# Kernel optimization log

Measured on AMD Instinct MI355X. Metric: run time of the kernel, lower is better.

Reference implementation:

```python
"""Hybrid parallel-branch decoder trunk (Griffin-style gated merge of four causal token mixers).

Inputs: x (BATCH, SEQ, D_MODEL) float32 plus per-layer stacked weights (leading DEPTH axis)
and one relative-position bias table shared by all layers.
Output: (BATCH, SEQ, D_MODEL).

Per layer:
  h = RMSNorm(x)
  z = h @ W_in   (single combined projection; columns partitioned among the mixers and the gates)
  A: chunked causal gMLP spatial gating      u * (tril(W_s) LN(v) + b)   over chunks of 128
  B: short gated conv                         B * conv3(C * x_in)
  C: dilated sliding-window attention, (window, dilation) = (128,1),(512,4),(2048,16),
     keys gathered by stride, T5 relative bias, groups mixed by softmax denominators
  D: multi-scale trailing mean pooling (2,4,8,16) minus identity, per-group linear, per-channel scale
  each branch -> D_MODEL, merged by per-channel sigmoid gates, one output projection, residual
  h2 = RMSNorm(x); x = x + relu(h2 W1)^2 W2
final RMSNorm.
"""
import math
import jax
import jax.numpy as jnp
from jax import lax

D_MODEL = 1024
BATCH = 8
SEQ = 2048
DEPTH = 2

W_A = 256
A_GROUPS = 4
CHUNK = 128
W_B = 256
CONV_WIDTH = 3
DILATION_PATTERNS = ((128, 1), (512, 4), (2048, 16))
C_GROUPS = 3
C_HEADS_PER_GROUP = 4
C_HEADS = C_GROUPS * C_HEADS_PER_GROUP
C_HEAD_DIM = 64
W_C_QKV = C_HEADS * C_HEAD_DIM
W_C = C_HEADS_PER_GROUP * C_HEAD_DIM
POOL_WINDOWS = (2, 4, 8, 16)
POOL_GROUPS = 4
W_D = 256
D_GROUP = W_D // POOL_GROUPS
N_BRANCH = 4
D_FF = 4 * D_MODEL
N_BUCKETS = 32
MAX_DISTANCE = 2048
EPS = 1e-6

IN_SPLITS = (W_A, W_A, W_B, W_B, W_B, W_C_QKV, W_C_QKV, W_C_QKV, W_D, N_BRANCH * D_MODEL)
D_IN = sum(IN_SPLITS)


def rmsnorm(x, g):
    x32 = x.astype(jnp.float32)
    y = x32 * lax.rsqrt(jnp.mean(jnp.square(x32), axis=-1, keepdims=True) + EPS)
    return y.astype(x.dtype) * g


def layernorm(x, g, b):
    x32 = x.astype(jnp.float32)
    mu = jnp.mean(x32, axis=-1, keepdims=True)
    var = jnp.mean(jnp.square(x32 - mu), axis=-1, keepdims=True)
    return ((x32 - mu) * lax.rsqrt(var + EPS)).astype(x.dtype) * g + b


def gmlp_spatial_gate(u, v, ln_g, ln_b, w_s, b_s):
    B, S, _ = v.shape
    u = jax.nn.gelu(u)
    v = layernorm(jax.nn.gelu(v), ln_g, ln_b)
    vc = v.reshape(B, S // CHUNK, CHUNK, A_GROUPS, W_A // A_GROUPS)
    causal = jnp.tril(jnp.ones((CHUNK, CHUNK), dtype=bool))
    w = jnp.where(causal[None], w_s, jnp.zeros_like(w_s))
    sv = jnp.einsum('gts,bcsgd->bctgd', w, vc) + b_s.T[None, None, :, :, None]
    return u * sv.reshape(B, S, W_A)


def causal_short_conv(z, w):
    S = z.shape[1]
    zp = jnp.pad(z, ((0, 0), (CONV_WIDTH - 1, 0), (0, 0)))
    y = w[0] * zp[:, 0:S]
    for j in range(1, CONV_WIDTH):
        y = y + w[j] * zp[:, j:j + S]
    return y


def t5_causal_bucket(dist):
    max_exact = N_BUCKETS // 2
    d_f = jnp.maximum(dist, 1).astype(jnp.float32)
    large = max_exact + (jnp.log(d_f / max_exact) / math.log(MAX_DISTANCE / max_exact)
                         * (N_BUCKETS - max_exact)).astype(jnp.int32)
    large = jnp.minimum(large, N_BUCKETS - 1)
    return jnp.where(dist < max_exact, dist, large)


def dilated_window_attention(q, k, v, bias_table, window, dil):
    """Causal dilated window attention: query t attends keys t, t-d, ..., t-window.
    q,k,v: (B,S,H,Dh); bias_table: (N_BUCKETS,H).
    Positions are regrouped by residue mod d, so the stride-d keys form a contiguous
    subsequence; a window of n = window/d steps is handled with banded blocks of n
    (current block + previous block). Returns normalised output (B,S,H,Dh) and
    log softmax denominator (B,S,H)."""
    B, S, H, Dh = q.shape
    n = window // dil
    Sp = -(-S // window) * window
    M = Sp // dil
    nb = M // n
    pad = ((0, 0), (0, Sp - S), (0, 0), (0, 0))

    def to_blocks(t):
        return jnp.pad(t, pad).reshape(B, nb, n, dil, H, Dh)

    def with_prev(t):
        prev = jnp.pad(t, ((0, 0), (1, 0), (0, 0), (0, 0), (0, 0), (0, 0)))[:, :nb]
        return jnp.concatenate([prev, t], axis=2)

    qb = to_blocks(q)
    kw = with_prev(to_blocks(k))
    vw = with_prev(to_blocks(v))
    s = jnp.einsum('bnqrhd,bnkrhd->bnrhqk', qb, kw).astype(jnp.float32) * (Dh ** -0.5)

    qi = jnp.arange(n)[:, None]
    ki = jnp.arange(2 * n)[None, :]
    delta = qi + n - ki
    band = (delta >= 0) & (delta <= n)
    blk = jnp.arange(nb)[:, None, None]
    valid = band[None] & ((blk > 0) | (ki >= n)[None])
    bias = bias_table[t5_causal_bucket(jnp.clip(delta, 0, None) * dil)]
    s = s + jnp.transpose(bias, (2, 0, 1)).astype(jnp.float32)[None, None, None]
    s = jnp.where(valid[None, :, None, None], s, -jnp.inf)
    m = jnp.max(s, axis=-1, keepdims=True)
    e = jnp.exp(s - m)
    den = jnp.sum(e, axis=-1, keepdims=True)
    o = jnp.einsum('bnrhqk,bnkrhd->bnqrhd', (e / den).astype(v.dtype), vw)
    lse = (m + jnp.log(den))[..., 0]
    o = o.reshape(B, Sp, H, Dh)[:, :S]
    lse = jnp.transpose(lse, (0, 1, 4, 2, 3)).reshape(B, Sp, H)[:, :S]
    return o, lse


def dilated_mixture(q, k, v, rel_bias):
    B, S, _ = q.shape
    shp = (B, S, C_GROUPS, C_HEADS_PER_GROUP, C_HEAD_DIM)
    q, k, v = q.reshape(shp), k.reshape(shp), v.reshape(shp)
    outs, lses = [], []
    for g, (window, dil) in enumerate(DILATION_PATTERNS):
        hs = slice(g * C_HEADS_PER_GROUP, (g + 1) * C_HEADS_PER_GROUP)
        o, lse = dilated_window_attention(q[:, :, g], k[:, :, g], v[:, :, g],
                                          rel_bias[:, hs], window, dil)
        outs.append(o)
        lses.append(lse)
    o = jnp.stack(outs, axis=2)
    alpha = jax.nn.softmax(jnp.stack(lses, axis=2), axis=2)
    out = jnp.einsum('bsgh,bsghd->bshd', alpha.astype(o.dtype), o)
    return out.reshape(B, S, W_C)


def multiscale_pool(z, w_pool, scale):
    B, S, _ = z.shape
    zg = z.reshape(B, S, POOL_GROUPS, D_GROUP).astype(jnp.float32)
    t = jnp.arange(S, dtype=jnp.float32)
    outs = []
    for gi, w in enumerate(POOL_WINDOWS):
        c = jnp.cumsum(zg[:, :, gi], axis=1)
        c_lag = jnp.pad(c, ((0, 0), (w, 0), (0, 0)))[:, :S]
        cnt = jnp.minimum(t + 1.0, float(w))
        outs.append((c - c_lag) / cnt[None, :, None])
    pooled = jnp.stack(outs, axis=2)
    y = (pooled - zg).astype(z.dtype)
    y = jnp.einsum('bsgd,gde->bsge', y, w_pool).reshape(B, S, W_D)
    return y * scale


def setup_inputs(seed: int = 0) -> dict:
    key = jax.random.key(seed)
    ks = jax.random.split(key, 21)
    L = DEPTH

    def nrm(k, shape, scale):
        return jax.random.normal(k, shape, jnp.float32) * scale

    return {
        "x": nrm(ks[0], (BATCH, SEQ, D_MODEL), 1.0),
        "norm_mix_g": 1.0 + nrm(ks[1], (L, D_MODEL), 0.05),
        "w_in": nrm(ks[2], (L, D_MODEL, D_IN), D_MODEL ** -0.5),
        "a_ln_g": 1.0 + nrm(ks[3], (L, W_A), 0.05),
        "a_ln_b": nrm(ks[4], (L, W_A), 0.02),
        "a_ws": nrm(ks[5], (L, A_GROUPS, CHUNK, CHUNK), CHUNK ** -0.5),
        "a_bs": 1.0 + nrm(ks[6], (L, A_GROUPS, CHUNK), 0.1),
        "w_a_out": nrm(ks[7], (L, W_A, D_MODEL), W_A ** -0.5),
        "b_conv": nrm(ks[8], (L, CONV_WIDTH, W_B), CONV_WIDTH ** -0.5),
        "w_b_out": nrm(ks[9], (L, W_B, D_MODEL), W_B ** -0.5),
        "rel_bias": nrm(ks[10], (N_BUCKETS, C_HEADS), 0.5),
        "w_c_out": nrm(ks[11], (L, W_C, D_MODEL), W_C ** -0.5),
        "d_w": nrm(ks[12], (L, POOL_GROUPS, D_GROUP, D_GROUP), D_GROUP ** -0.5),
        "d_scale": 1.0 + nrm(ks[13], (L, W_D), 0.1),
        "w_d_out": nrm(ks[14], (L, W_D, D_MODEL), W_D ** -0.5),
        "w_o": nrm(ks[15], (L, D_MODEL, D_MODEL), D_MODEL ** -0.5),
        "norm_ff_g": 1.0 + nrm(ks[16], (L, D_MODEL), 0.05),
        "w_ff1": nrm(ks[17], (L, D_MODEL, D_FF), D_MODEL ** -0.5),
        "w_ff2": nrm(ks[18], (L, D_FF, D_MODEL), D_FF ** -0.5),
        "final_g": 1.0 + nrm(ks[19], (D_MODEL,), 0.05),
    }


def reference(x, norm_mix_g, w_in, a_ln_g, a_ln_b, a_ws, a_bs, w_a_out, b_conv, w_b_out,
              rel_bias, w_c_out, d_w, d_scale, w_d_out, w_o, norm_ff_g, w_ff1, w_ff2, final_g):
    B, S, _ = x.shape
    split_at = [sum(IN_SPLITS[:i + 1]) for i in range(len(IN_SPLITS) - 1)]
    for l in range(DEPTH):
        h = rmsnorm(x, norm_mix_g[l])
        z = h @ w_in[l]
        a_u, a_v, b_b, b_c, b_x, c_q, c_k, c_v, d_z, gates = jnp.split(z, split_at, axis=-1)

        y_a = gmlp_spatial_gate(a_u, a_v, a_ln_g[l], a_ln_b[l], a_ws[l], a_bs[l]) @ w_a_out[l]
        y_b = (b_b * causal_short_conv(b_c * b_x, b_conv[l])) @ w_b_out[l]
        y_c = dilated_mixture(c_q, c_k, c_v, rel_bias) @ w_c_out[l]
        y_d = multiscale_pool(d_z, d_w[l], d_scale[l]) @ w_d_out[l]

        g = jax.nn.sigmoid(gates).reshape(B, S, N_BRANCH, D_MODEL)
        merged = (g[:, :, 0] * y_a + g[:, :, 1] * y_b
                  + g[:, :, 2] * y_c + g[:, :, 3] * y_d)
        x = x + merged @ w_o[l]

        h2 = rmsnorm(x, norm_ff_g[l])
        x = x + jnp.square(jax.nn.relu(h2 @ w_ff1[l])) @ w_ff2[l]
    return rmsnorm(x, final_g)
```

## Files before the change

kernel.hip:

```cpp
#include <hip/hip_runtime.h>
#include <stdint.h>
#include <stdio.h>

namespace C {
constexpr int D = 1024, NB = 8, S = 2048, T = NB * S, L = 2;
constexpr int DIN = 7936, DFF = 4096;
constexpr float EPS = 1e-6f;
constexpr size_t MiB = 1u << 20;
constexpr size_t WS_CTL = 0, CTL_ZERO_BYTES = 256 * 1024;
constexpr size_t WS_SSQ = 1 * MiB;
constexpr size_t WS_WSB = 2 * MiB;
constexpr size_t WS_WSUM = 2 * MiB + 196608;
constexpr size_t WS_DWT = 2 * MiB + 131072;
constexpr size_t WS_WIN = 3 * MiB;
constexpr size_t WS_WOUT = WS_WIN + 15 * MiB + MiB / 2;
constexpr size_t WS_WO = WS_WOUT + 2 * MiB;
constexpr size_t WS_W1 = WS_WO + 2 * MiB;
constexpr size_t WS_W2 = WS_W1 + 8 * MiB;
constexpr size_t WS_XB = 40 * MiB;
constexpr size_t WS_ZA = 72 * MiB;
constexpr size_t WS_ZB = 88 * MiB;
constexpr size_t WS_ZQKV = 112 * MiB;
constexpr size_t WS_ZD = 184 * MiB;
constexpr size_t WS_G = 192 * MiB;
constexpr size_t WS_MERGED = 72 * MiB;
constexpr size_t WS_PART = 112 * MiB;
constexpr size_t WS_H = 112 * MiB;
constexpr size_t WS_END = 256 * MiB;
constexpr int CW_PANEL = 32768;
constexpr int CW_GMAX = 2048;
constexpr int I8_N0 = 1280;
constexpr size_t OUT_W2T1 = 32 * MiB, OUT_XQ = 40 * MiB, OUT_WGQ = 56 * MiB, OUT_WSC = 56 * MiB + (size_t)7936 * 1024;
constexpr int CW_BAR = 4096;
constexpr int RING_BYTES = 131072, LDSCTL_OFF = RING_BYTES, MISC_OFF = LDSCTL_OFF + 320, RTAB_OFF = RING_BYTES + 1024  , CTAB_OFF = RING_BYTES + 2048  , XTAB_OFF = CTAB_OFF + 8192  , LDS_BYTES = CTAB_OFF + 16384;
}
#define LAS __attribute__((address_space(3)))
#define GAS __attribute__((address_space(1)))
__device__ __forceinline__ float bf2f(unsigned short v) { return __uint_as_float((unsigned)v << 16); }
__device__ __forceinline__ unsigned f2bf(float f) { unsigned u = __float_as_uint(f); return (u + 0x7fffu + ((u >> 16) & 1u)) >> 16; }
typedef float f32x2_t_ __attribute__((ext_vector_type(2))); typedef __bf16 bf16x2_t_ __attribute__((ext_vector_type(2)));
__device__ __forceinline__ unsigned pk2(float lo, float hi) { const f32x2_t_ v = {lo, hi}; const bf16x2_t_ b = __builtin_convertvector(v, bf16x2_t_); return __builtin_bit_cast(unsigned, b); }
__device__ __forceinline__ float sigmoidf_(float x) { return __builtin_amdgcn_rcpf(1.0f + __builtin_amdgcn_exp2f(-1.4426950408889634f * x)); }
__device__ __forceinline__ float gelu_tanh(float x) { const float u = 0.7978845608028654f * (x + 0.044715f * x * x * x); return x * sigmoidf_(2.0f * u); }
template <int X> __device__ __forceinline__ float swz_xor(float v) { return __int_as_float(__builtin_amdgcn_ds_swizzle(__float_as_int(v), 0x1F | (X << 10))); }
__device__ __forceinline__ float half_sum(float v) { const auto r = __builtin_amdgcn_permlane32_swap(__float_as_uint(v), __float_as_uint(v), false, false); return __uint_as_float(r[0]) + __uint_as_float(r[1]); }
__device__ __forceinline__ float half_max(float v) { const auto r = __builtin_amdgcn_permlane32_swap(__float_as_uint(v), __float_as_uint(v), false, false); return fmaxf(__uint_as_float(r[0]), __uint_as_float(r[1])); }
__device__ __forceinline__ float wave_sum(float v) { v += swz_xor<1>(v); v += swz_xor<2>(v); v += swz_xor<4>(v); v += swz_xor<8>(v); v += swz_xor<16>(v); return half_sum(v); }
__device__ __forceinline__ int t5_bucket(int dist) {
    if (dist < 16) return dist;
    int k = 16;
    k += dist >= 22; k += dist >= 30; k += dist >= 40; k += dist >= 54; k += dist >= 73; k += dist >= 99; k += dist >= 134; k += dist >= 182;
    k += dist >= 246; k += dist >= 332; k += dist >= 450; k += dist >= 609; k += dist >= 825; k += dist >= 1117; k += dist >= 1513;
    return k;
}
__device__ __forceinline__ float row_rstd16(const float* SSQ, int row) {
    typedef float f4 __attribute__((ext_vector_type(4)));
    const f4* p = (const f4*)(SSQ + (size_t)row * 16); const f4 a = p[0], b = p[1], c = p[2], d = p[3];
    const float s = ((a.x + a.y) + (a.z + a.w)) + ((b.x + b.y) + (b.z + b.w)) + ((c.x + c.y) + (c.z + c.w)) + ((d.x + d.y) + (d.z + d.w));
    return rsqrtf(s * (1.0f / C::D) + C::EPS);
}
namespace pg8 {
#define PG8_LAS __attribute__((address_space(3)))
typedef unsigned short bf16_t;
typedef short bf16x8 __attribute__((ext_vector_type(8)));
typedef float f32x4 __attribute__((ext_vector_type(4)));
typedef unsigned u32x4 __attribute__((ext_vector_type(4)));
typedef int i32x4 __attribute__((ext_vector_type(4)));
constexpr int WCS = 64, BJS = 32;
constexpr int BM = 256, BK = 64, HALF = 128, HTB = HALF * BK * 2  , STAGE_BYTES = 8 * HTB, NXCD = 8, WGM = 8;

__host__ __device__ __forceinline__ int lds_byte(int r, int c) { const int st = (r >> 4) * 2 + (c >> 5), rr = r & 15, cc = c & 31, ob = rr * 64 + cc * 2; return st * 1024 + (ob ^ (((ob >> 9) & 1) << 5)); }
__host__ __device__ __forceinline__ void stage_rc(int b, int& R, int& C) { const int st = b / 1024, sb = b % 1024, swz = sb ^ (((sb >> 9) & 1) << 5); R = (st >> 1) * 16 + swz / 64; C = (st & 1) * 32 + (swz % 64) / 2; }
__host__ __device__ __forceinline__ int perm32(int rho) { const int n = rho >> 4, i = rho & 15; return 8 * (i >> 2) + 4 * n + (i & 3); }

struct Unit { int pm, pn, ko; };
struct Gemm { const bf16_t* A; const bf16_t* Bt; int M, N, K, lda, ldb; };

struct StaticOrder {
    int nM, nN, nwg, G, c;
    __host__ __device__ void init(int M, int N, int G_, int c_) { nM = M / BM; nN = N / BM; nwg = nM * nN; G = G_; c = c_; }
    __host__ __device__ bool next(int i, Unit& u) const {
        const long L = (long)i * G + c; if (L >= nwg) return false;
        int wgid = (int)L; { const int q = nwg / NXCD, r = nwg % NXCD, xcd = wgid % NXCD, off = wgid / NXCD; wgid = (xcd < r ? xcd * (q + 1) : r * (q + 1) + (xcd - r) * q) + off; }
        const int nig = WGM * nN, gid = wgid / nig, fm = gid * WGM, gsz = (nM - fm) < WGM ? (nM - fm) : WGM;
        u.pm = fm + ((wgid % nig) % gsz); u.pn = (wgid % nig) / gsz; u.ko = 0; return true;
    }
    __device__ __forceinline__ void a_ready(const Unit&) const {}
    __device__ __forceinline__ void done(const Unit&) const {}
};
struct PartOrder {
    int pm, l0, nl, h0, cnt;
    __host__ __device__ void init(int c, int NL) { const int x = c % NXCD, off = c / NXCD, gq = off / WGM; pm = x * WGM + off % WGM;
        if (gq == 0) { l0 = 0; nl = 1; h0 = NL; cnt = 5; } else { l0 = 1 + 3 * (gq - 1); nl = 3; h0 = NL + 4 + 4 * (gq - 1); cnt = 7; } }
    __host__ __device__ int tile(int i) const { return i < nl ? l0 + i : h0 + (i - nl); }
    __host__ __device__ int slot(int pn, int NL) const { return pn < NL ? pn - l0 : nl + pn - h0; }
    __host__ __device__ bool next(int i, Unit& u) const { if (i >= cnt) return false; u.pm = pm; u.pn = tile(i); u.ko = 0; return true; }
    __device__ __forceinline__ void a_ready(const Unit&) const {}
    __device__ __forceinline__ void done(const Unit&) const {}
};

__device__ __forceinline__ unsigned cvt_pk_bf16(float lo, float hi) { unsigned r; asm volatile("v_cvt_pk_bf16_f32 %0, %1, %2" : "=v"(r) : "v"(lo), "v"(hi)); return r; }
typedef float f32x2 __attribute__((ext_vector_type(2)));
struct EpiInproj {
    static constexpr bool PERM = true, AFTER_DRAIN = false, I8 = false; static constexpr int NST = 16;
    const float* SSQ; bf16_t *za, *zb, *zqkv, *zd; unsigned char* g; const PG8_LAS float* rtab; int pm_tab; unsigned char* wsb;
    __device__ __forceinline__ void operator()(const f32x4 (&acc)[2][2][4][2], const Unit& u, int wr, int wc, int fr, int fq) const {
        const int row0 = u.pm * BM + wr * 64 + fr, pn = u.pn;
        bf16_t* base = za; int ldc = 512, colt = pn * 256, mode = 1;
        if (pn >= 15) { mode = 2; colt = (pn - 15) * 256; }
        else if (pn >= 14) { base = zd; ldc = 256; colt = 0; mode = 0; }
        else if (pn >= 5) { base = zqkv; ldc = 2304; colt = (pn - 5) * 256; mode = 0; }
        else if (pn >= 2) { base = zb; ldc = 768; colt = (pn - 2) * 256; mode = 0; }
        const int col0 = colt + wc * WCS + 8 * fq;
        const __amdgpu_buffer_rsrc_t wrs = __builtin_amdgcn_make_buffer_rsrc(wsb, 0, (int)C::WS_END, 0x00020000);
        const size_t boff = (size_t)((const unsigned char*)base - wsb), goff = (size_t)(g - wsb);
        const float qsc = (pn >= 5 && pn < 8) ? 0.18033688011112042f : 1.0f;
        float rs[8];
        if (u.pm == pm_tab) {
#pragma unroll
            for (int i = 0; i < 8; ++i) rs[i] = rtab[wr * 64 + fr + (i >> 2) * HALF + (i & 3) * 16];
        } else {
#pragma unroll
            for (int i = 0; i < 8; ++i) { const f32x4 t = *(const f32x4*)(SSQ + (size_t)(row0 + (i >> 2) * HALF + (i & 3) * 16) * 16 + fq * 4); rs[i] = (t[0] + t[1]) + (t[2] + t[3]); }
#pragma unroll
            for (int i = 0; i < 8; ++i) { float v = rs[i]; v += swz_xor<16>(v); v = half_sum(v); rs[i] = rsqrtf(v * (1.0f / C::D) + C::EPS); }
        }
#pragma unroll
        for (int ai = 0; ai < 2; ++ai)
#pragma unroll
            for (int m = 0; m < 4; ++m) {
                const int row = row0 + ai * HALF + m * 16; const float rstd = rs[ai * 4 + m] * qsc;
#pragma unroll
                for (int bj = 0; bj < 2; ++bj) {
                    f32x4 v0 = acc[ai][bj][m][0] * rstd, v1 = acc[ai][bj][m][1] * rstd;
                    if (mode == 2) {
                        unsigned lo = 0, hi = 0;
#pragma unroll
                        for (int e = 0; e < 4; ++e) { lo = __builtin_amdgcn_cvt_pk_u8_f32(__builtin_floorf(sigmoidf_(v0[e]) * 255.0f + 0.5f), e, lo); hi = __builtin_amdgcn_cvt_pk_u8_f32(__builtin_floorf(sigmoidf_(v1[e]) * 255.0f + 0.5f), e, hi); }
                        typedef unsigned u32x2 __attribute__((ext_vector_type(2)));
                        __builtin_amdgcn_raw_buffer_store_b64((u32x2){lo, hi}, wrs, (unsigned)(goff + (size_t)row * 4096 + col0 + bj * BJS), 0, 16);
                    } else {
                        if (mode == 1) {
#pragma unroll
                            for (int e = 0; e < 4; ++e) { v0[e] = gelu_tanh(v0[e]); v1[e] = gelu_tanh(v1[e]); }
                        }
                        u32x4 w; w.x = cvt_pk_bf16(v0[0], v0[1]); w.y = cvt_pk_bf16(v0[2], v0[3]); w.z = cvt_pk_bf16(v1[0], v1[1]); w.w = cvt_pk_bf16(v1[2], v1[3]);
                        __builtin_amdgcn_raw_buffer_store_b128(w, wrs, (unsigned)(boff + ((size_t)row * ldc + col0 + bj * BJS) * 2), 0, 16);
                    }
                }
            }
    }
};
struct EpiInprojI8 {
    static constexpr bool PERM = true, AFTER_DRAIN = false, I8 = true; static constexpr int NST = 16;
    bf16_t *za, *zb, *zqkv, *zd; unsigned char* g; const PG8_LAS float *ctab, *xtab; unsigned char* wsb; int pn_off, l0, nl, h0;
    __device__ __forceinline__ void operator()(const f32x4 (&acc)[2][2][4][2], const Unit& u, int wr, int wc, int fr, int fq) const {
        const int row0 = u.pm * BM + wr * 64 + fr, pn = u.pn + pn_off;
        bf16_t* base = za; int ldc = 512, colt = pn * 256, mode = 1;
        if (pn >= 15) { mode = 2; colt = (pn - 15) * 256; }
        else if (pn >= 14) { base = zd; ldc = 256; colt = 0; mode = 0; }
        else if (pn >= 5) { base = zqkv; ldc = 2304; colt = (pn - 5) * 256; mode = 0; }
        else if (pn >= 2) { base = zb; ldc = 768; colt = (pn - 2) * 256; mode = 0; }
        const int col0 = colt + wc * WCS + 8 * fq;
        const __amdgpu_buffer_rsrc_t wrs = __builtin_amdgcn_make_buffer_rsrc(wsb, 0, (int)C::WS_END, 0x00020000);
        const size_t boff = (size_t)((const unsigned char*)base - wsb), goff = (size_t)(g - wsb);
        const float qsc = (pn >= 5 && pn < 8) ? 0.18033688011112042f : 1.0f;
        float xs[8];
#pragma unroll
        for (int i = 0; i < 8; ++i) xs[i] = xtab[wr * 64 + fr + (i >> 2) * HALF + (i & 3) * 16];
#pragma unroll
        for (int bj = 0; bj < 2; ++bj) {
            const PG8_LAS float* cp = ctab + (u.pn < 10 ? u.pn - l0 : nl + u.pn - h0) * 256 + wc * WCS + 8 * fq + bj * BJS; const f32x4 cf0 = *(const PG8_LAS f32x4*)cp * qsc, cf1 = *(const PG8_LAS f32x4*)(cp + 4) * qsc;
#pragma unroll
            for (int ai = 0; ai < 2; ++ai)
#pragma unroll
                for (int m = 0; m < 4; ++m) {
                    const int row = row0 + ai * HALF + m * 16;
                    {
                    const i32x4 a0 = __builtin_bit_cast(i32x4, acc[ai][bj][m][0]), a1 = __builtin_bit_cast(i32x4, acc[ai][bj][m][1]);
                    const float xf = xs[ai * 4 + m]; f32x4 v0 = __builtin_convertvector(a0, f32x4) * (cf0 * xf), v1 = __builtin_convertvector(a1, f32x4) * (cf1 * xf);
                    if (mode == 2) {
                        unsigned lo = 0, hi = 0;
#pragma unroll
                        for (int e = 0; e < 4; ++e) { lo = __builtin_amdgcn_cvt_pk_u8_f32(__builtin_floorf(sigmoidf_(v0[e]) * 255.0f + 0.5f), e, lo); hi = __builtin_amdgcn_cvt_pk_u8_f32(__builtin_floorf(sigmoidf_(v1[e]) * 255.0f + 0.5f), e, hi); }
                        typedef unsigned u32x2 __attribute__((ext_vector_type(2)));
                        __builtin_amdgcn_raw_buffer_store_b64((u32x2){lo, hi}, wrs, (unsigned)(goff + (size_t)row * 4096 + col0 + bj * BJS), 0, 16);
                    } else {
                        if (mode == 1) {
#pragma unroll
                            for (int e = 0; e < 4; ++e) { v0[e] = gelu_tanh(v0[e]); v1[e] = gelu_tanh(v1[e]); }
                        }
                        u32x4 w; w.x = cvt_pk_bf16(v0[0], v0[1]); w.y = cvt_pk_bf16(v0[2], v0[3]); w.z = cvt_pk_bf16(v1[0], v1[1]); w.w = cvt_pk_bf16(v1[2], v1[3]);
                        __builtin_amdgcn_raw_buffer_store_b128(w, wrs, (unsigned)(boff + ((size_t)row * ldc + col0 + bj * BJS) * 2), 0, 16);
                    }
                    }
                }
        }
    }
};
struct EpiFF1 {
    static constexpr bool PERM = true, AFTER_DRAIN = false, I8 = false; static constexpr int NST = 16;
    const float* SSQ; bf16_t* H; const PG8_LAS float* rtab; int pm_tab;
    __device__ __forceinline__ void operator()(const f32x4 (&acc)[2][2][4][2], const Unit& u, int wr, int wc, int fr, int fq) const {
        const int row0 = u.pm * BM + wr * 64 + fr, col0 = u.pn * BM + wc * WCS + 8 * fq;
        const __amdgpu_buffer_rsrc_t hrs = __builtin_amdgcn_make_buffer_rsrc(H, 0, (int)((size_t)C::T * C::DFF * 2), 0x00020000);
        float rs[8];
        if (u.pm == pm_tab) {
#pragma unroll
            for (int i = 0; i < 8; ++i) rs[i] = rtab[wr * 64 + fr + (i >> 2) * HALF + (i & 3) * 16];
        } else {
#pragma unroll
            for (int i = 0; i < 8; ++i) { const f32x4 t = *(const f32x4*)(SSQ + (size_t)(row0 + (i >> 2) * HALF + (i & 3) * 16) * 16 + fq * 4); rs[i] = (t[0] + t[1]) + (t[2] + t[3]); }
#pragma unroll
            for (int i = 0; i < 8; ++i) { float v = rs[i]; v += swz_xor<16>(v); v = half_sum(v); rs[i] = rsqrtf(v * (1.0f / C::D) + C::EPS); }
        }
#pragma unroll
        for (int ai = 0; ai < 2; ++ai)
#pragma unroll
            for (int m = 0; m < 4; ++m) {
                const int row = row0 + ai * HALF + m * 16; const float rstd = rs[ai * 4 + m];
#pragma unroll
                for (int bj = 0; bj < 2; ++bj) {
                    f32x4 v0 = acc[ai][bj][m][0] * rstd, v1 = acc[ai][bj][m][1] * rstd;
#pragma unroll
                    for (int e = 0; e < 4; ++e) { const float a = fmaxf(v0[e], 0.f), b = fmaxf(v1[e], 0.f); v0[e] = a * a; v1[e] = b * b; }
                    u32x4 w; w.x = cvt_pk_bf16(v0[0], v0[1]); w.y = cvt_pk_bf16(v0[2], v0[3]); w.z = cvt_pk_bf16(v1[0], v1[1]); w.w = cvt_pk_bf16(v1[2], v1[3]);
                    __builtin_amdgcn_raw_buffer_store_b128(w, hrs, (unsigned)(((size_t)row * C::DFF + col0 + bj * BJS) * 2), 0, 16);
                }
            }
    }
};
struct EpiFF1I8 {
    static constexpr bool PERM = true, AFTER_DRAIN = false, I8 = true; static constexpr int NST = 16;
    bf16_t* H; const PG8_LAS float *ctab, *xtab;
    __device__ __forceinline__ void operator()(const f32x4 (&acc)[2][2][4][2], const Unit& u, int wr, int wc, int fr, int fq) const {
        const int row0 = u.pm * BM + wr * 64 + fr, col0 = u.pn * BM + wc * WCS + 8 * fq;
        const __amdgpu_buffer_rsrc_t hrs = __builtin_amdgcn_make_buffer_rsrc(H, 0, (int)((size_t)C::T * C::DFF * 2), 0x00020000);
        float xs[8];
#pragma unroll
        for (int i = 0; i < 8; ++i) xs[i] = xtab[wr * 64 + fr + (i >> 2) * HALF + (i & 3) * 16];
#pragma unroll
        for (int bj = 0; bj < 2; ++bj) {
            const PG8_LAS float* cp = ctab + (u.pn >> 2) * 256 + wc * WCS + 8 * fq + bj * BJS; const f32x4 cf0 = *(const PG8_LAS f32x4*)cp, cf1 = *(const PG8_LAS f32x4*)(cp + 4);
#pragma unroll
            for (int ai = 0; ai < 2; ++ai)
#pragma unroll
                for (int m = 0; m < 4; ++m) {
                    const int row = row0 + ai * HALF + m * 16;
                    const i32x4 a0 = __builtin_bit_cast(i32x4, acc[ai][bj][m][0]), a1 = __builtin_bit_cast(i32x4, acc[ai][bj][m][1]);
                    const float xf = xs[ai * 4 + m]; f32x4 v0 = __builtin_convertvector(a0, f32x4) * (cf0 * xf), v1 = __builtin_convertvector(a1, f32x4) * (cf1 * xf);
#pragma unroll
                    for (int e = 0; e < 4; ++e) { const float a = fmaxf(v0[e], 0.f), b = fmaxf(v1[e], 0.f); v0[e] = a * a; v1[e] = b * b; }
                    u32x4 w; w.x = cvt_pk_bf16(v0[0], v0[1]); w.y = cvt_pk_bf16(v0[2], v0[3]); w.z = cvt_pk_bf16(v1[0], v1[1]); w.w = cvt_pk_bf16(v1[2], v1[3]);
                    __builtin_amdgcn_raw_buffer_store_b128(w, hrs, (unsigned)(((size_t)row * C::DFF + col0 + bj * BJS) * 2), 0, 16);
                }
        }
    }
};
struct EpiResid {
    static constexpr bool PERM = true, AFTER_DRAIN = false, I8 = false; static constexpr int NST = 0;
    bf16_t* XB; float* SSQ;
    __device__ __forceinline__ void operator()(const f32x4 (&acc)[2][2][4][2], const Unit& u, int wr, int wc, int fr, int fq) const {
        const int row0 = u.pm * BM + wr * 64 + fr, col0 = u.pn * BM + wc * WCS + 8 * fq;
        u32x4 xv[2][4][2];
#pragma unroll
        for (int ai = 0; ai < 2; ++ai)
#pragma unroll
            for (int m = 0; m < 4; ++m)
#pragma unroll
                for (int bj = 0; bj < 2; ++bj) xv[ai][m][bj] = *(const u32x4*)(XB + (size_t)(row0 + ai * HALF + m * 16) * C::D + col0 + bj * BJS);
        asm volatile("" ::: "memory");
#pragma unroll
        for (int ai = 0; ai < 2; ++ai)
#pragma unroll
            for (int m = 0; m < 4; ++m) {
                const int row = row0 + ai * HALF + m * 16; float ss = 0.f;
#pragma unroll
                for (int bj = 0; bj < 2; ++bj) {
                    const u32x4 xr = xv[ai][m][bj]; u32x4 w;
#pragma unroll
                    for (int q = 0; q < 4; ++q) {
                        const f32x4& a = acc[ai][bj][m][q >> 1];
                        const float y0 = __uint_as_float(xr[q] << 16) + a[2 * (q & 1)], y1 = __uint_as_float(xr[q] & 0xffff0000u) + a[2 * (q & 1) + 1];
                        w[q] = cvt_pk_bf16(y0, y1);
                        const float r0 = __uint_as_float(w[q] << 16), r1 = __uint_as_float(w[q] & 0xffff0000u);
                        ss += r0 * r0 + r1 * r1;
                    }
                    *(u32x4*)(XB + (size_t)row * C::D + col0 + bj * BJS) = w;
                }
                ss += swz_xor<16>(ss); ss = half_sum(ss);
                if (fq == 0) SSQ[(size_t)row * 16 + u.pn * 4 + wc] = ss;
            }
    }
};
template <bool I8> __device__ __forceinline__ f32x4 mma16(bf16x8 b, bf16x8 a, f32x4 c) {
    if constexpr (I8) return __builtin_bit_cast(f32x4, __builtin_amdgcn_mfma_i32_16x16x64_i8(__builtin_bit_cast(i32x4, b), __builtin_bit_cast(i32x4, a), __builtin_bit_cast(i32x4, c), 0, 0, 0));
    else return __builtin_amdgcn_mfma_f32_16x16x32_bf16(b, a, c, 0, 0, 0);
}
template <class Epi, class Sched, bool ALIGN_EPI = false, bool SP2 = false>
__device__ __forceinline__ void gemm_phase(PG8_LAS unsigned char* lds, const Gemm g, const Sched& S, const Epi& E, const int wid_in) {
    int lane; asm volatile("v_mbcnt_lo_u32_b32 %0, -1, 0\n\tv_mbcnt_hi_u32_b32 %0, -1, %0" : "=v"(lane));
    const int wid = wid_in, tid = wid * 64 + lane, wr = wid >> 2, wc = wid & 3, fr = lane & 15, fq = lane >> 4;
    const int K = g.K, nt = K / BK;
    unsigned voffA[2], voffB[2];
#pragma unroll
    for (int i = 0; i < 2; ++i) { int R, C; stage_rc(tid * 16 + i * 8192, R, C); const int Rb = Epi::PERM ? (WCS * (R >> 5) + perm32(R & 31)) : R;
        voffA[i] = (unsigned)(R * g.lda + C) * 2u; voffB[i] = (unsigned)(Rb * g.ldb + C) * 2u; }
    const size_t kstep = (size_t)(BK * 2);
    const size_t hstepA = (size_t)HALF * g.lda * 2, hstepB = (size_t)BJS * g.ldb * 2;
    const size_t tstepA = 2 * hstepA, tstepB = (size_t)BM * g.ldb * 2;
    const unsigned ldsw = (unsigned)wid * 1024u;
    const int aoff = lds_byte(wr * 64 + fr, fq * 8), boff = lds_byte(wc * 32 + fr, fq * 8);
#define PG8_SA(b, h) (((b) * 2 + (h)) * HTB)
#define PG8_SB(b, h) ((4 + (b) * 2 + (h)) * HTB)
#define PG8_STAGE(bufoff, gbase, voff) do { _Pragma("unroll") for (int _i = 0; _i < 2; ++_i) \
        __builtin_amdgcn_global_load_lds((const unsigned*)((const char*)(gbase) + (voff)[_i]), (PG8_LAS unsigned*)(lds + (bufoff) + ldsw + _i * 8192), 16, 0, 0); } while (0)
#define PG8_LDA(dst, b, h) do { _Pragma("unroll") for (int m = 0; m < 4; ++m) _Pragma("unroll") for (int k = 0; k < 2; ++k) dst[m][k] = *(const PG8_LAS bf16x8*)(lds + PG8_SA(b, h) + aoff + m * 2048 + k * 1024); } while (0)
#define PG8_LDB(dst, b, h) do { _Pragma("unroll") for (int n = 0; n < 2; ++n) _Pragma("unroll") for (int k = 0; k < 2; ++k) dst[n][k] = *(const PG8_LAS bf16x8*)(lds + PG8_SB(b, h) + boff + n * 2048 + k * 1024); } while (0)
#define PG8_MMA(ai, bj, At, Bt) do { __builtin_amdgcn_s_setprio(1); _Pragma("unroll") for (int m = 0; m < 4; ++m) _Pragma("unroll") for (int n = 0; n < 2; ++n) _Pragma("unroll") for (int k = 0; k < 2; ++k) \
        acc[ai][bj][m][n] = mma16<Epi::I8>(Bt[n][k], At[m][k], acc[ai][bj][m][n]); __builtin_amdgcn_s_setprio(0); } while (0)
#define PG8_WAIT_V(n) asm volatile("s_waitcnt vmcnt(" #n ")" ::: "memory")
#define PG8_WAIT_L(n) asm volatile("s_waitcnt lgkmcnt(" #n ")" ::: "memory")
#define PG8_BAR __builtin_amdgcn_s_barrier()
#define PG8_SCHED __builtin_amdgcn_sched_barrier(0)
    Unit cur, nxt; int ui = 0;
    if (!S.next(0, cur)) return;
    f32x4 acc[2][2][4][2];
#pragma unroll
    for (int a = 0; a < 2; ++a)
#pragma unroll
        for (int b = 0; b < 2; ++b)
#pragma unroll
            for (int m = 0; m < 4; ++m)
#pragma unroll
                for (int n = 0; n < 2; ++n) acc[a][b][m][n] = (f32x4){0.f, 0.f, 0.f, 0.f};
    bf16x8 At[4][2], B0[2][2], B1[2][2];
    const char* cA = (const char*)g.A + (size_t)cur.pm * tstepA + (size_t)cur.ko * 2; const char* cB = (const char*)g.Bt + (size_t)cur.pn * tstepB + (size_t)cur.ko * 2;
    S.a_ready(cur);
    if constexpr (SP2) {
        PG8_STAGE(PG8_SB(0, 0), cB, voffB); PG8_STAGE(PG8_SB(0, 1), cB + hstepB, voffB); PG8_STAGE(PG8_SA(0, 0), cA, voffA); PG8_STAGE(PG8_SA(0, 1), cA + hstepA, voffA);
        if (wr == 1) PG8_BAR;
        PG8_WAIT_V(2); PG8_BAR;
        PG8_STAGE(PG8_SB(1, 0), cB + kstep, voffB); PG8_STAGE(PG8_SA(1, 0), cA + kstep, voffA); PG8_STAGE(PG8_SB(1, 1), cB + hstepB + kstep, voffB);
        PG8_WAIT_V(6); PG8_BAR;
    } else {
        PG8_STAGE(PG8_SB(0, 0), cB, voffB); PG8_STAGE(PG8_SA(0, 0), cA, voffA); PG8_STAGE(PG8_SB(0, 1), cB + hstepB, voffB); PG8_STAGE(PG8_SA(0, 1), cA + hstepA, voffA);
        if (wr == 1) PG8_BAR;
        PG8_WAIT_V(4); PG8_BAR;
        PG8_STAGE(PG8_SB(1, 0), cB + kstep, voffB); PG8_STAGE(PG8_SA(1, 0), cA + kstep, voffA); PG8_STAGE(PG8_SB(1, 1), cB + hstepB + kstep, voffB);
        PG8_WAIT_V(6); PG8_BAR;
    }
    for (;;) {
        const bool has_next = S.next(ui + 1, nxt);
        const char* nA = has_next ? (const char*)g.A + (size_t)nxt.pm * tstepA + (size_t)nxt.ko * 2 : cA; const char* nB = has_next ? (const char*)g.Bt + (size_t)nxt.pn * tstepB + (size_t)nxt.ko * 2 : cB;
        for (int t = 0; t < nt; t += 2) {
            const bool last = (t == nt - 2);
            const char* a1 = cA + (size_t)(t + 1) * kstep;
            const char* a2 = last ? nA : cA + (size_t)(t + 2) * kstep; const char* b2 = last ? nB : cB + (size_t)(t + 2) * kstep;
            const char* a3 = a2 + kstep; const char* b3 = b2 + kstep;
            if (last && has_next) S.a_ready(nxt);
            if constexpr (SP2) {
            PG8_LDB(B0, 0, 0); PG8_LDB(B1, 0, 1); PG8_SCHED; PG8_LDA(At, 0, 0); PG8_STAGE(PG8_SA(1, 1), a1 + hstepA, voffA);
            PG8_WAIT_V(8); PG8_WAIT_L(0); PG8_BAR; PG8_MMA(0, 0, At, B0); PG8_MMA(0, 1, At, B1); PG8_BAR; PG8_SCHED;
            PG8_LDA(At, 0, 1); PG8_STAGE(PG8_SB(0, 0), b2, voffB); PG8_STAGE(PG8_SB(0, 1), b2 + hstepB, voffB); PG8_STAGE(PG8_SA(0, 0), a2, voffA);
            PG8_WAIT_V(8); PG8_WAIT_L(0); PG8_BAR; PG8_MMA(1, 0, At, B0); PG8_MMA(1, 1, At, B1); PG8_BAR; PG8_SCHED;
            PG8_LDB(B0, 1, 0); PG8_LDB(B1, 1, 1); PG8_SCHED; PG8_LDA(At, 1, 0); PG8_STAGE(PG8_SA(0, 1), a2 + hstepA, voffA);
            PG8_WAIT_V(8); PG8_WAIT_L(0); PG8_BAR; PG8_MMA(0, 0, At, B0); PG8_MMA(0, 1, At, B1); PG8_BAR; PG8_SCHED;
            PG8_LDA(At, 1, 1); PG8_STAGE(PG8_SB(1, 0), b3, voffB); PG8_STAGE(PG8_SB(1, 1), b3 + hstepB, voffB); PG8_STAGE(PG8_SA(1, 0), a3, voffA);
            PG8_WAIT_V(8); PG8_WAIT_L(0); PG8_BAR; PG8_MMA(1, 0, At, B0); PG8_MMA(1, 1, At, B1); PG8_BAR; PG8_SCHED;
            } else {
            PG8_LDB(B0, 0, 0); PG8_SCHED; PG8_LDA(At, 0, 0); PG8_STAGE(PG8_SA(1, 1), a1 + hstepA, voffA);
            PG8_WAIT_L(8); PG8_BAR; PG8_WAIT_L(0); PG8_MMA(0, 0, At, B0); PG8_BAR; PG8_SCHED;
            PG8_LDB(B1, 0, 1); PG8_STAGE(PG8_SB(0, 0), b2, voffB);
            PG8_BAR; PG8_WAIT_L(0); PG8_MMA(0, 1, At, B1); PG8_BAR;
            PG8_LDA(At, 0, 1); PG8_STAGE(PG8_SA(0, 0), a2, voffA);
            PG8_BAR; PG8_WAIT_L(0); PG8_MMA(1, 0, At, B0); PG8_BAR; PG8_SCHED;
            PG8_STAGE(PG8_SB(0, 1), b2 + hstepB, voffB);
            PG8_WAIT_V(6); PG8_BAR; PG8_MMA(1, 1, At, B1); PG8_BAR;
            PG8_LDB(B0, 1, 0); PG8_SCHED; PG8_LDA(At, 1, 0); PG8_STAGE(PG8_SA(0, 1), a2 + hstepA, voffA);
            PG8_WAIT_L(8); PG8_BAR; PG8_WAIT_L(0); PG8_MMA(0, 0, At, B0); PG8_BAR; PG8_SCHED;
            PG8_LDB(B1, 1, 1); PG8_STAGE(PG8_SB(1, 0), b3, voffB);
            PG8_BAR; PG8_WAIT_L(0); PG8_MMA(0, 1, At, B1); PG8_BAR;
            PG8_LDA(At, 1, 1); PG8_STAGE(PG8_SA(1, 0), a3, voffA);
            PG8_BAR; PG8_WAIT_L(0); PG8_MMA(1, 0, At, B0); PG8_BAR; PG8_SCHED;
            PG8_STAGE(PG8_SB(1, 1), b3 + hstepB, voffB);
            PG8_WAIT_V(6); PG8_BAR; PG8_MMA(1, 1, At, B1); PG8_BAR;
            }
        }
        if constexpr (ALIGN_EPI) { if (wr == 0) PG8_BAR; }
        if constexpr (!Epi::AFTER_DRAIN) { E(acc, cur, wr, wc, fr, fq); S.done(cur); }
        if (!has_next) break;
#pragma unroll
        for (int a = 0; a < 2; ++a)
#pragma unroll
            for (int b = 0; b < 2; ++b)
#pragma unroll
                for (int m = 0; m < 4; ++m)
#pragma unroll
                    for (int n = 0; n < 2; ++n) acc[a][b][m][n] = (f32x4){0.f, 0.f, 0.f, 0.f};
        cur = nxt; cA = nA; cB = nB; ++ui;
        if constexpr (ALIGN_EPI) { if (wr == 1) PG8_BAR; }
    }
    PG8_WAIT_V(0);
    if constexpr (!ALIGN_EPI) { if (wr == 0) PG8_BAR; }
    PG8_BAR;
    if constexpr (Epi::AFTER_DRAIN) { E.fused(acc, cur, wr, wc, fr, fq, lds, wid, lane); S.done(cur); }
#undef PG8_SA
#undef PG8_SB
#undef PG8_STAGE
#undef PG8_LDA
#undef PG8_LDB
#undef PG8_MMA
#undef PG8_WAIT_V
#undef PG8_WAIT_L
#undef PG8_BAR
#undef PG8_SCHED
}
}
namespace pg8 {
__device__ __forceinline__ void gemm_merge_phase(PG8_LAS unsigned char* lds, const bf16_t* A, const bf16_t* Bt, const unsigned char* G, bf16_t* O, const int vcu, const int nwgs, const int wid_in) {
    int lane; asm volatile("v_mbcnt_lo_u32_b32 %0, -1, 0\n\tv_mbcnt_hi_u32_b32 %0, -1, %0" : "=v"(lane));
    const int wid = wid_in, tid = wid * 64 + lane, wr = wid >> 2, wc = wid & 3, fr = lane & 15, fq = lane >> 4;
    constexpr int K = C::D, nt = K / BK, LD = C::D;
    constexpr int NUNITS = (C::T / 256) * (C::D / 128);
    unsigned voffA[2], voffB[2];
#pragma unroll
    for (int i = 0; i < 2; ++i) { int R, Cc; stage_rc(tid * 16 + i * 8192, R, Cc); const int Rb = (R & ~31) + perm32(R & 31);
        voffA[i] = (unsigned)(R * LD + Cc) * 2u; voffB[i] = (unsigned)(Rb * LD + Cc) * 2u; }
    constexpr size_t kstep = (size_t)(BK * 2), hstep = (size_t)HALF * LD * 2;
    const unsigned ldsw = (unsigned)wid * 1024u;
    const int aoff = lds_byte(wr * 64 + fr, fq * 8), boff = lds_byte(wc * 32 + fr, fq * 8);
#define PG8_SA(b, h) (((b) * 2 + (h)) * HTB)
#define PG8_SB(b, h) ((4 + (b) * 2 + (h)) * HTB)
#define PG8_STAGE(bufoff, gbase, voff) do { _Pragma("unroll") for (int _i = 0; _i < 2; ++_i) \
        __builtin_amdgcn_global_load_lds((const unsigned*)((const char*)(gbase) + (voff)[_i]), (PG8_LAS unsigned*)(lds + (bufoff) + ldsw + _i * 8192), 16, 0, 0); } while (0)
#define PG8_LDA(dst, b, h) do { _Pragma("unroll") for (int m = 0; m < 4; ++m) _Pragma("unroll") for (int k = 0; k < 2; ++k) dst[m][k] = *(const PG8_LAS bf16x8*)(lds + PG8_SA(b, h) + aoff + m * 2048 + k * 1024); } while (0)
#define PG8_LDB(dst, b, h) do { _Pragma("unroll") for (int n = 0; n < 2; ++n) _Pragma("unroll") for (int k = 0; k < 2; ++k) dst[n][k] = *(const PG8_LAS bf16x8*)(lds + PG8_SB(b, h) + boff + n * 2048 + k * 1024); } while (0)
#define PG8_MMA(ai, At, Bt) do { __builtin_amdgcn_s_setprio(1); _Pragma("unroll") for (int m = 0; m < 4; ++m) _Pragma("unroll") for (int n = 0; n < 2; ++n) _Pragma("unroll") for (int k = 0; k < 2; ++k) \
        acc[ai][m][n] = __builtin_amdgcn_mfma_f32_16x16x32_bf16(Bt[n][k], At[m][k], acc[ai][m][n], 0, 0, 0); __builtin_amdgcn_s_setprio(0); } while (0)
#define PG8_WAIT_V(n) asm volatile("s_waitcnt vmcnt(" #n ")" ::: "memory")
#define PG8_WAIT_L(n) asm volatile("s_waitcnt lgkmcnt(" #n ")" ::: "memory")
#define PG8_BAR __builtin_amdgcn_s_barrier()
#define PG8_SCHED __builtin_amdgcn_sched_barrier(0)
    int L = vcu;
    if (L >= NUNITS) return;
    f32x4 acc[2][4][2], tot[2][4][2];
#pragma unroll
    for (int a = 0; a < 2; ++a)
#pragma unroll
        for (int m = 0; m < 4; ++m)
#pragma unroll
            for (int n = 0; n < 2; ++n) { acc[a][m][n] = (f32x4){0.f, 0.f, 0.f, 0.f}; tot[a][m][n] = (f32x4){0.f, 0.f, 0.f, 0.f}; }
    bf16x8 At[4][2], B0[2][2];
    const char* cA = (const char*)A + (size_t)(L >> 3) * (2 * hstep); const char* cB = (const char*)Bt + (size_t)(L & 7) * hstep;
    PG8_STAGE(PG8_SB(0, 0), cB, voffB); PG8_STAGE(PG8_SA(0, 0), cA, voffA); PG8_STAGE(PG8_SA(0, 1), cA + hstep, voffA);
    if (wr == 1) PG8_BAR;
    PG8_WAIT_V(2); PG8_BAR;
    PG8_STAGE(PG8_SB(1, 0), cB + kstep, voffB); PG8_STAGE(PG8_SA(1, 0), cA + kstep, voffA);
    PG8_WAIT_V(4); PG8_BAR;
    for (;;) {
        const int Ln = L + nwgs; const bool has_next = Ln < NUNITS;
        const char* nA = has_next ? (const char*)A + (size_t)(Ln >> 3) * (2 * hstep) : cA; const char* nB = has_next ? (const char*)Bt + (size_t)(Ln & 7) * hstep : cB;
        const int row0 = (L >> 3) * BM + wr * 64 + fr, col0 = (L & 7) * HALF + wc * 32 + 8 * fq;
#pragma unroll 1
        for (int seg = 0; seg < 4; ++seg) {
            typedef unsigned u32x2 __attribute__((ext_vector_type(2)));
            u32x2 gv[2][4];
            int r0g = row0; asm volatile("" : "+v"(r0g));
#pragma unroll
            for (int ai = 0; ai < 2; ++ai)
#pragma unroll
                for (int m = 0; m < 4; ++m) gv[ai][m] = *(const u32x2*)(G + (size_t)(r0g + ai * HALF + m * 16) * 4096 + seg * 1024 + col0);
#pragma unroll
            for (int h2 = 0; h2 < 2; ++h2) {
                const int t = seg * 4 + h2 * 2;
                const bool last = (t == nt - 2);
                const char* a1 = cA + (size_t)(t + 1) * kstep;
                const char* a2 = last ? nA : cA + (size_t)(t + 2) * kstep; const char* b2 = last ? nB : cB + (size_t)(t + 2) * kstep;
                const char* a3 = a2 + kstep; const char* b3 = b2 + kstep;
                PG8_LDB(B0, 0, 0); PG8_SCHED; PG8_LDA(At, 0, 0); PG8_STAGE(PG8_SA(1, 1), a1 + hstep, voffA);
                PG8_WAIT_V(6); PG8_WAIT_L(0); PG8_BAR; PG8_MMA(0, At, B0); PG8_BAR; PG8_SCHED;
                PG8_LDA(At, 0, 1); PG8_STAGE(PG8_SB(0, 0), b2, voffB); PG8_STAGE(PG8_SA(0, 0), a2, voffA);
                PG8_WAIT_V(6); PG8_WAIT_L(0); PG8_BAR; PG8_MMA(1, At, B0); PG8_BAR; PG8_SCHED;
                PG8_LDB(B0, 1, 0); PG8_SCHED; PG8_LDA(At, 1, 0); PG8_STAGE(PG8_SA(0, 1), a2 + hstep, voffA);
                PG8_WAIT_V(6); PG8_WAIT_L(0); PG8_BAR; PG8_MMA(0, At, B0); PG8_BAR; PG8_SCHED;
                PG8_LDA(At, 1, 1); PG8_STAGE(PG8_SB(1, 0), b3, voffB); PG8_STAGE(PG8_SA(1, 0), a3, voffA);
                PG8_WAIT_V(6); PG8_WAIT_L(0); PG8_BAR; PG8_MMA(1, At, B0); PG8_BAR; PG8_SCHED;
            }
#pragma unroll
            for (int ai = 0; ai < 2; ++ai)
#pragma unroll
                for (int m = 0; m < 4; ++m) {
                    const u32x2 gb = gv[ai][m];
#pragma unroll
                    for (int q = 0; q < 4; ++q) {
                        tot[ai][m][0][q] += (float)((gb.x >> (8 * q)) & 255u) * (1.0f / 255.0f) * acc[ai][m][0][q];
                        tot[ai][m][1][q] += (float)((gb.y >> (8 * q)) & 255u) * (1.0f / 255.0f) * acc[ai][m][1][q];
                    }
                    acc[ai][m][0] = (f32x4){0.f, 0.f, 0.f, 0.f}; acc[ai][m][1] = (f32x4){0.f, 0.f, 0.f, 0.f};
                }
        }
        int r0e = row0; asm volatile("" : "+v"(r0e));
#pragma unroll
        for (int ai = 0; ai < 2; ++ai)
#pragma unroll
            for (int m = 0; m < 4; ++m) {
                const f32x4 v0 = tot[ai][m][0], v1 = tot[ai][m][1];
                u32x4 w; w.x = cvt_pk_bf16(v0[0], v0[1]); w.y = cvt_pk_bf16(v0[2], v0[3]); w.z = cvt_pk_bf16(v1[0], v1[1]); w.w = cvt_pk_bf16(v1[2], v1[3]);
                *(u32x4*)(O + (size_t)(r0e + ai * HALF + m * 16) * C::D + col0) = w;
                tot[ai][m][0] = (f32x4){0.f, 0.f, 0.f, 0.f}; tot[ai][m][1] = (f32x4){0.f, 0.f, 0.f, 0.f};
            }
        if (!has_next) break;
        L = Ln; cA = nA; cB = nB;
    }
    PG8_WAIT_V(0);
    if (wr == 0) PG8_BAR;
    PG8_BAR;
#undef PG8_SA
#undef PG8_SB
#undef PG8_STAGE
#undef PG8_LDA
#undef PG8_LDB
#undef PG8_MMA
#undef PG8_WAIT_V
#undef PG8_WAIT_L
#undef PG8_BAR
#undef PG8_SCHED
}
}
#define XB_TMO      128
#define XB_XCNT(j)  (256  + 64 * (j))
#define XB_XSUB(j)  (1280 + 64 * (j))
#define XB_XGEN(j)  (2304 + 64 * (j))
#define XB_TOP      3328
#define XB_TOPGEN   3392
#define XCD_BAR_WORDS 3456
#define XB_SPIN_CAP (1u << 18)

__device__ __forceinline__ unsigned xb_ld(unsigned* p)              { return __hip_atomic_load(p, __ATOMIC_RELAXED, __HIP_MEMORY_SCOPE_AGENT); }
__device__ __forceinline__ unsigned xb_add(unsigned* p, unsigned v) { return __hip_atomic_fetch_add(p, v, __ATOMIC_RELAXED, __HIP_MEMORY_SCOPE_AGENT); }
__device__ __forceinline__ unsigned xb_xcc_id() { return (unsigned)__builtin_amdgcn_s_getreg((3 << 11) | 20) & 0xFu; }
#define XB_SPIN(cond, bar) do { unsigned _sp = 0; while (cond) { __builtin_amdgcn_s_sleep(1); \
    if ((++_sp & 255u) == 0u) { if (xb_ld(&(bar)[XB_TMO])) break; if (_sp > XB_SPIN_CAP) { atomicAdd(&(bar)[XB_TMO], 1u); break; } } } } while (0)

struct XcdBarrier {
    unsigned* bar; unsigned x;
    volatile LAS unsigned* st;
};

__device__ __forceinline__ XcdBarrier xcd_barrier_post(unsigned* bar, volatile LAS unsigned* st) {
    XcdBarrier b; b.bar = bar; b.x = xb_xcc_id(); b.st = st;
    if (threadIdx.x == 0) (void)xb_add(&bar[XB_XCNT(b.x)], 1u);
    return b;
}
__device__ __forceinline__ void xcd_barrier_complete(unsigned* bar, unsigned x, unsigned& nloc, unsigned& nx) {
    const unsigned G = gridDim.x * gridDim.y * gridDim.z;
    unsigned sum, cnt, mine, sp = 0u;
    for (;;) {
        sum = 0u; cnt = 0u; mine = 0u;
#pragma unroll
        for (unsigned j = 0; j < 16; ++j) { const unsigned c = xb_ld(&bar[XB_XCNT(j)]); sum += c; cnt += (c > 0u) ? 1u : 0u; mine = (j == x) ? c : mine; }
        if (sum == G) break;
        __builtin_amdgcn_s_sleep(1);
        if ((++sp & 255u) == 0u) { if (xb_ld(&bar[XB_TMO])) break; if (sp > XB_SPIN_CAP) { atomicAdd(&bar[XB_TMO], 1u); break; } }
    }
    nloc = mine > 0u ? mine : 1u; nx = cnt > 0u ? cnt : 1u;
}

__device__ __forceinline__ void xcd_barrier(const XcdBarrier& b) {
    asm volatile("s_waitcnt vmcnt(0)" ::: "memory");
    __syncthreads();
    if (threadIdx.x == 0) {
        unsigned* bar = b.bar;
        __builtin_amdgcn_s_waitcnt(0);
        unsigned nloc = b.st[0], nx = b.st[1];
        if (nloc == 0u) { xcd_barrier_complete(bar, b.x, nloc, nx); b.st[0] = nloc; b.st[1] = nx; }
        const unsigned old = xb_add(&bar[XB_XSUB(b.x)], 1u);
        const unsigned gen = old / nloc;
        if (old + 1u == (gen + 1u) * nloc) {
            __builtin_amdgcn_fence(__ATOMIC_RELEASE, "agent");
            asm volatile("s_waitcnt vmcnt(0)" ::: "memory");
            const unsigned og = xb_add(&bar[XB_TOP], 1u);
            const unsigned tg = og / nx;
            if (og + 1u == (tg + 1u) * nx) xb_add(&bar[XB_TOPGEN], 1u);
            else XB_SPIN(xb_ld(&bar[XB_TOPGEN]) == tg, bar);
            __builtin_amdgcn_fence(__ATOMIC_ACQUIRE, "agent");
            xb_add(&bar[XB_XGEN(b.x)], 1u);
            asm volatile("s_waitcnt vmcnt(0)" ::: "memory");
        } else {
            XB_SPIN(xb_ld(&bar[XB_XGEN(b.x)]) == gen, bar);
            __builtin_amdgcn_fence(__ATOMIC_ACQUIRE, "agent");
            asm volatile("s_waitcnt vmcnt(0)" ::: "memory");
        }
    }
    __syncthreads();
}
typedef unsigned short bf16_t;
typedef short bf16x8 __attribute__((ext_vector_type(8)));
typedef float f32x4 __attribute__((ext_vector_type(4)));
typedef unsigned u32x4 __attribute__((ext_vector_type(4)));
typedef unsigned u32x2 __attribute__((ext_vector_type(2)));

__device__ __forceinline__ unsigned q8pack(float a, float b, float c, float d, float s) {
    const int qa = (int)__builtin_rintf(fminf(fmaxf(a * s, -127.f), 127.f)), qb = (int)__builtin_rintf(fminf(fmaxf(b * s, -127.f), 127.f)), qc = (int)__builtin_rintf(fminf(fmaxf(c * s, -127.f), 127.f)), qd = (int)__builtin_rintf(fminf(fmaxf(d * s, -127.f), 127.f));
    return (unsigned)(qa & 255) | ((unsigned)(qb & 255) << 8) | ((unsigned)(qc & 255) << 16) | ((unsigned)(qd & 255) << 24);
}
__device__ __forceinline__ void ph_prologue(const float* __restrict__ x, bf16_t* __restrict__ XB, float* __restrict__ SSQ, unsigned char* __restrict__ XQ, float* __restrict__ XS, int gw, int ngw, int lane) {
    for (int row = gw; row < C::T; row += ngw) {
        const f32x4* xr = (const f32x4*)(x + (size_t)row * C::D) + lane;
        u32x2* br = (u32x2*)(XB + (size_t)row * C::D) + lane;
        f32x4 v[4]; float s = 0.f, amx = 0.f;
#pragma unroll
        for (int j = 0; j < 4; ++j) v[j] = __builtin_nontemporal_load(xr + 64 * j);
#pragma unroll
        for (int j = 0; j < 4; ++j) { u32x2 w; w.x = pk2(v[j].x, v[j].y); w.y = pk2(v[j].z, v[j].w); br[64 * j] = w;
            const float a = __uint_as_float(w.x << 16), b = __uint_as_float(w.x & 0xffff0000u), c = __uint_as_float(w.y << 16), d = __uint_as_float(w.y & 0xffff0000u); s += (a * a + b * b) + (c * c + d * d);
            amx = fmaxf(fmaxf(amx, fmaxf(fabsf(a), fabsf(b))), fmaxf(fabsf(c), fabsf(d))); v[j] = (f32x4){a, b, c, d}; }
        s = wave_sum(s);
        if (lane < 4) { f32x4 o = {lane == 0 ? s : 0.f, 0.f, 0.f, 0.f}; *(f32x4*)(SSQ + (size_t)row * 16 + lane * 4) = o; }
        amx = fmaxf(amx, swz_xor<1>(amx)); amx = fmaxf(amx, swz_xor<2>(amx)); amx = fmaxf(amx, swz_xor<4>(amx)); amx = fmaxf(amx, swz_xor<8>(amx)); amx = fmaxf(amx, swz_xor<16>(amx)); amx = half_max(amx);
        amx = fmaxf(amx, 1e-30f);
        const float qs = 127.0f / amx;
        unsigned* qr = (unsigned*)(XQ + (size_t)row * C::D) + lane;
#pragma unroll
        for (int j = 0; j < 4; ++j) qr[64 * j] = q8pack(v[j].x, v[j].y, v[j].z, v[j].w, qs);
        if (lane == 0) XS[row] = amx * (1.0f / 127.0f) * rsqrtf(s * (1.0f / C::D) + C::EPS);
    }
}
__device__ __forceinline__ float quant_row(const u32x4 a, const u32x4 b, u32x4& o) {
    float f[16];
    f[0] = __uint_as_float(a.x << 16); f[1] = __uint_as_float(a.x & 0xffff0000u); f[2] = __uint_as_float(a.y << 16); f[3] = __uint_as_float(a.y & 0xffff0000u);
    f[4] = __uint_as_float(a.z << 16); f[5] = __uint_as_float(a.z & 0xffff0000u); f[6] = __uint_as_float(a.w << 16); f[7] = __uint_as_float(a.w & 0xffff0000u);
    f[8] = __uint_as_float(b.x << 16); f[9] = __uint_as_float(b.x & 0xffff0000u); f[10] = __uint_as_float(b.y << 16); f[11] = __uint_as_float(b.y & 0xffff0000u);
    f[12] = __uint_as_float(b.z << 16); f[13] = __uint_as_float(b.z & 0xffff0000u); f[14] = __uint_as_float(b.w << 16); f[15] = __uint_as_float(b.w & 0xffff0000u);
    float amx = 0.f;
#pragma unroll
    for (int i = 0; i < 16; ++i) amx = fmaxf(amx, fabsf(f[i]));
    amx = fmaxf(amx, swz_xor<1>(amx)); amx = fmaxf(amx, swz_xor<2>(amx)); amx = fmaxf(amx, swz_xor<4>(amx)); amx = fmaxf(amx, swz_xor<8>(amx)); amx = fmaxf(amx, swz_xor<16>(amx)); amx = half_max(amx);
    amx = fmaxf(amx, 1e-30f);
    const float s = 127.0f / amx;
    o.x = q8pack(f[0], f[1], f[2], f[3], s); o.y = q8pack(f[4], f[5], f[6], f[7], s); o.z = q8pack(f[8], f[9], f[10], f[11], s); o.w = q8pack(f[12], f[13], f[14], f[15], s);
    return amx;
}
__device__ __forceinline__ void ph_quant(const bf16_t* __restrict__ W, unsigned char* __restrict__ Q, const size_t qstride, float* __restrict__ SC, const int n0, const int n1,
                                         const bf16_t* __restrict__ XB, const float* __restrict__ SSQ, unsigned char* __restrict__ XQ, float* __restrict__ XS, const bool do_x, int gw, int ngw, int lane) {
    for (int n = n0 + gw; n < n1; n += 2 * ngw) {
        const bool two = n + ngw < n1;
        const u32x4* s0 = (const u32x4*)(W + (size_t)n * C::D) + 2 * lane; const u32x4* s1 = (const u32x4*)(W + (size_t)(two ? n + ngw : n) * C::D) + 2 * lane;
        const u32x4 a0 = s0[0], b0 = s0[1], a1 = s1[0], b1 = s1[1];
        u32x4 o0, o1; const float m0 = quant_row(a0, b0, o0), m1 = quant_row(a1, b1, o1);
        *((u32x4*)(Q + (size_t)n * qstride) + lane) = o0;
        if (lane == 0) SC[n] = m0 * (1.0f / 127.0f);
        if (two) { *((u32x4*)(Q + (size_t)(n + ngw) * qstride) + lane) = o1; if (lane == 0) SC[n + ngw] = m1 * (1.0f / 127.0f); }
    }
    if (do_x) for (int row = gw; row < C::T; row += 4 * ngw) {
        u32x4 a[4], b[4]; float rstd[4];
#pragma unroll
        for (int r = 0; r < 4; ++r) { const int rr = (row + r * ngw < C::T) ? row + r * ngw : row; const u32x4* src = (const u32x4*)(XB + (size_t)rr * C::D) + 2 * lane; a[r] = src[0]; b[r] = src[1]; rstd[r] = row_rstd16(SSQ, rr); }
#pragma unroll
        for (int r = 0; r < 4; ++r) {
            u32x4 o; const float amx = quant_row(a[r], b[r], o);
            if (row + r * ngw < C::T) { *((u32x4*)(XQ + (size_t)(row + r * ngw) * C::D) + lane) = o; if (lane == 0) XS[row + r * ngw] = amx * (1.0f / 127.0f) * rstd[r]; }
        }
    }
}
__device__ __forceinline__ void ph_final(const bf16_t* __restrict__ XB, float* __restrict__ out, const float* __restrict__ g, const float* __restrict__ SSQ, int gw, int ngw, int lane) {
    const f32x4* gr = (const f32x4*)g + lane;
    f32x4 gg[4];
#pragma unroll
    for (int j = 0; j < 4; ++j) gg[j] = gr[64 * j];
    for (int row = 2 * gw; row < C::T; row += 2 * ngw) {
        u32x2 w[2][4]; float rstd[2];
#pragma unroll
        for (int r = 0; r < 2; ++r) { const u32x2* br = (const u32x2*)(XB + (size_t)(row + r) * C::D) + lane;
#pragma unroll
            for (int j = 0; j < 4; ++j) w[r][j] = __builtin_nontemporal_load(br + 64 * j);
            rstd[r] = row_rstd16(SSQ, row + r); }
#pragma unroll
        for (int r = 0; r < 2; ++r) { f32x4* orow = (f32x4*)(out + (size_t)(row + r) * C::D) + lane;
#pragma unroll
            for (int j = 0; j < 4; ++j) { f32x4 o;
                o.x = __uint_as_float(w[r][j].x << 16) * rstd[r] * gg[j].x; o.y = __uint_as_float(w[r][j].x & 0xffff0000u) * rstd[r] * gg[j].y; o.z = __uint_as_float(w[r][j].y << 16) * rstd[r] * gg[j].z; o.w = __uint_as_float(w[r][j].y & 0xffff0000u) * rstd[r] * gg[j].w;
                __builtin_nontemporal_store(o, orow + 64 * j); } }
    }
}
__device__ __forceinline__ void transpose_item(const float* __restrict__ W, int K, int N, bf16_t* __restrict__ WT, int ldd, int koff, const float* __restrict__ scale, LAS float* scr, int item, int lane) {
    const int nblk = N / 32, kb = item / nblk, nb = item % nblk, k0 = 64 * kb, n0 = 32 * nb;
    float wv_[32];
    const float* wp_ = W + (size_t)(k0 + (lane >> 5)) * N + n0 + (lane & 31);
#pragma unroll
    for (int i = 0; i < 32; ++i) wv_[i] = __builtin_nontemporal_load(wp_ + (size_t)(2 * i) * N);
    const float sc0 = scale ? scale[k0 + (lane & 31) * 2] : 1.0f, sc1 = scale ? scale[k0 + (lane & 31) * 2 + 1] : 1.0f;
#pragma unroll
    for (int i = 0; i < 32; ++i) { const float se = __shfl(sc0, i), so = __shfl(sc1, i); scr[(2 * i + (lane >> 5)) * 33 + (lane & 31)] = wv_[i] * ((lane >> 5) ? so : se); }
    asm volatile("s_waitcnt lgkmcnt(0)" ::: "memory");
    const int c = lane & 7;
#pragma unroll
    for (int j = 0; j < 4; ++j) { const int n = (lane >> 3) + 8 * j; const LAS float* s = scr + (8 * c) * 33 + n;
        u32x4 o; o.x = pk2(s[0 * 33], s[1 * 33]); o.y = pk2(s[2 * 33], s[3 * 33]); o.z = pk2(s[4 * 33], s[5 * 33]); o.w = pk2(s[6 * 33], s[7 * 33]);
        *(u32x4*)(WT + (size_t)(n0 + n) * ldd + koff + k0 + 8 * c) = o; }
    asm volatile("s_waitcnt lgkmcnt(0)" ::: "memory");
}
struct ConvArgs { const float *w_in, *g_mix, *w_a, *w_b, *w_c, *w_d, *d_scale, *w_o, *w_ff1, *g_ff, *w_ff2; bf16_t *WinT, *WoutT, *WoT, *W1T, *W2T; };
__device__ __forceinline__ void ph_convert(const ConvArgs& a, LAS float* scr, int gw, int ngw, int lane) {
    constexpr int I_IN = (C::D / 64) * (C::DIN / 32), I_OUT = (256 / 64) * (C::D / 32), I_O = (C::D / 64) * (C::D / 32), I_1 = (C::D / 64) * (C::DFF / 32), I_2 = (C::DFF / 64) * (C::D / 32);
    constexpr int NITEMS = I_IN + 4 * I_OUT + I_O + I_1 + I_2;
    for (int it = gw; it < NITEMS; it += ngw) {
        int r = it;
        if (r < I_IN) { transpose_item(a.w_in, C::D, C::DIN, a.WinT, C::D, 0, a.g_mix, scr, r, lane); continue; } r -= I_IN;
        if (r < I_OUT) { transpose_item(a.w_a, 256, C::D, a.WoutT, C::D, 0, nullptr, scr, r, lane); continue; } r -= I_OUT;
        if (r < I_OUT) { transpose_item(a.w_b, 256, C::D, a.WoutT, C::D, 256, nullptr, scr, r, lane); continue; } r -= I_OUT;
        if (r < I_OUT) { transpose_item(a.w_c, 256, C::D, a.WoutT, C::D, 512, nullptr, scr, r, lane); continue; } r -= I_OUT;
        if (r < I_OUT) { transpose_item(a.w_d, 256, C::D, a.WoutT, C::D, 768, a.d_scale, scr, r, lane); continue; } r -= I_OUT;
        if (r < I_O) { transpose_item(a.w_o, C::D, C::D, a.WoT, C::D, 0, nullptr, scr, r, lane); continue; } r -= I_O;
        if (r < I_1) { transpose_item(a.w_ff1, C::D, C::DFF, a.W1T, C::D, 0, a.g_ff, scr, r, lane); continue; } r -= I_1;
        transpose_item(a.w_ff2, C::DFF, C::D, a.W2T, C::DFF, 0, nullptr, scr, r, lane);
    }
}
typedef float f32x16 __attribute__((ext_vector_type(16)));
typedef short v4i16_t __attribute__((ext_vector_type(4)));
__device__ __forceinline__ v4i16_t lds_tr16(LAS unsigned char* p) { return __builtin_amdgcn_ds_read_tr16_b64_v4i16((LAS v4i16_t*)p); }
__device__ __forceinline__ unsigned cvtpk(float lo, float hi) { return pk2(lo, hi); }
constexpr int ATT_VSTRIDE = 192, ATT_KSTRIDE = 144, ATT_KOFF = 32 * ATT_VSTRIDE, ATT_WAVE_LDS = ATT_KOFF + 32 * ATT_KSTRIDE;
__host__ __device__ constexpr int att_lpad(int g) { return g == 0 ? 96 : (g == 1 ? 160 : 64); }
__host__ __device__ constexpr int att_lsize(int g) { return 2 * att_lpad(g) + 160; }
__host__ __device__ constexpr int att_lshift(int g) { return g == 1 ? 5 : 30; }
__host__ __device__ constexpr int att_lphys(int g) { return att_lsize(g) + (att_lsize(g) >> att_lshift(g)) + 1; }
__host__ __device__ constexpr int att_lbase(int g) { return g == 0 ? 0 : (g == 1 ? att_lphys(0) : att_lphys(0) + att_lphys(1)); }
constexpr int ATT_LUT_BYTES = 4864, ATT_XS = 136, ATT_XA_OFF = ATT_LUT_BYTES, ATT_XL_OFF = ATT_XA_OFF + 256 * ATT_XS, ATT_W_OFF = ATT_XL_OFF + 1024;
static_assert(4 * (att_lbase(2) + att_lphys(2)) <= ATT_LUT_BYTES && ATT_W_OFF + 8 * ATT_WAVE_LDS <= 131072, "attention LDS");
__device__ __forceinline__ void ph_attn(const bf16_t* __restrict__ Z, const float* __restrict__ rel_bias, bf16_t* __restrict__ MIX, LAS unsigned char* lds, int wgi, int nwg, int tid, int wv) {
    const int lane = tid & 63, ql = lane & 31, hi = lane >> 5;
    LAS float* lut = (LAS float*)lds; LAS unsigned char* wlds = lds + ATT_W_OFF + wv * ATT_WAVE_LDS;
    LAS unsigned char* xa = lds + ATT_XA_OFF; LAS float* xl = (LAS float*)(lds + ATT_XL_OFF);
    const int tr_off = (4 * hi + ((lane & 15) >> 2)) * ATT_VSTRIDE + (((lane >> 4) & 1) * 16 + (lane & 3) * 4) * 2;
    for (int item = wgi; item < C::NB * 4 * 8; item += nwg) {
        const int bh = item >> 3, b = bh >> 2, hh = bh & 3, J = (item >> 1) & 3, h8 = item & 1;
        const size_t rowb = (size_t)b * C::S;
        __syncthreads();
        for (int i = tid; i < att_lsize(0) + att_lsize(1) + att_lsize(2); i += 512) {
            const int g = i < att_lsize(0) ? 0 : (i < att_lsize(0) + att_lsize(1) ? 1 : 2);
            const int li = i - (g == 0 ? 0 : (g == 1 ? att_lsize(0) : att_lsize(0) + att_lsize(1)));
            const int dl = li - (g == 0 ? att_lpad(0) : (g == 1 ? att_lpad(1) : att_lpad(2)));
            float v = -INFINITY;
            if (dl >= 0 && dl <= 128) v = rel_bias[t5_bucket(dl << (2 * g)) * 12 + g * 4 + hh] * 1.4426950408889634f;
            lut[(g == 0 ? att_lbase(0) : (g == 1 ? att_lbase(1) : att_lbase(2))) + li + (li >> (g == 0 ? att_lshift(0) : (g == 1 ? att_lshift(1) : att_lshift(2))))] = v;
        }
        __syncthreads();
        const int tqA = 512 * J + 16 * (4 * wv + (ql >> 3)) + 8 * h8 + (ql & 7), tA0 = 512 * J + 64 * wv + 8 * h8;
        const int t0 = 512 * J + 8 * h8 + wv, tqB = t0 + 16 * ql;
        const int tlA = (4 * wv + (ql >> 3)) * 8 + (ql & 7), tlB = ql * 8 + wv;
#pragma unroll 1
        for (int pass = 0; pass < 2; ++pass) {
            const int tq = pass == 0 ? tqA : tqB;
            float m_run = -1e30f, l_run = 0.f;
            f32x16 o0, o1;
#pragma unroll
            for (int r = 0; r < 16; ++r) { o0[r] = 0.f; o1[r] = 0.f; }
            bf16x8 qf[4], k1[4], v1[4];
#define ATT_LOADT(KN, VN, gg, kkt) do { const int ssh_ = 2 * (gg); const int rg_ = t0 & ((1 << ssh_) - 1); \
                _Pragma("unroll") for (int i_ = 0; i_ < 4; ++i_) { const int c_ = lane + 64 * i_; \
                    const bf16_t* rp_ = Z + (rowb + (size_t)((((kkt) * 32 + (c_ >> 3)) << ssh_) + rg_)) * 2304 + (gg) * 256 + hh * 64 + (c_ & 7) * 8; \
                    KN[i_] = *(const bf16x8*)(rp_ + 768); VN[i_] = *(const bf16x8*)(rp_ + 1536); } } while (0)
#define ATT_LOADQ(gg) do { const bf16_t* qp_ = Z + (rowb + (size_t)tq) * 2304 + (gg) * 256 + hh * 64 + 8 * hi; \
                _Pragma("unroll") for (int s_ = 0; s_ < 4; ++s_) qf[s_] = *(const bf16x8*)(qp_ + 16 * s_); } while (0)
#define ATT_MQ0(gg) ((gg) == 0 ? tA0 : (t0 >> (2 * (gg))))
#define ATT_SPAN(gg) ((gg) == 0 ? 55 : 31 * (16 >> (2 * (gg))))
#define ATT_KLO(gg) (((ATT_MQ0(gg) - 128) > 0 ? (ATT_MQ0(gg) - 128) : 0) >> 5)
#define ATT_KHI(gg) ((ATT_MQ0(gg) + ATT_SPAN(gg)) >> 5)
            const int gend = pass == 0 ? 1 : 3;
#define ATT_NEXT(gv, kv) do { if ((gv) < gend) { if ((kv) < ATT_KHI(gv)) ++(kv); else { ++(gv); if ((gv) < gend) (kv) = ATT_KLO(gv); } } } while (0)
            int g0_ = pass == 0 ? 0 : 1, kt0_ = ATT_KLO(g0_);
            int qg = g0_;
            ATT_LOADQ(qg);
            ATT_LOADT(k1, v1, g0_, kt0_);
            for (;;) {
                bf16x8 kf[4], vr[4];
#pragma unroll
                for (int s = 0; s < 4; ++s) { kf[s] = k1[s]; vr[s] = v1[s]; }
                const int cg = g0_, csh = 2 * g0_, ckt = kt0_;
                ATT_NEXT(g0_, kt0_);
                const bool more = g0_ < gend;
                asm volatile("s_waitcnt lgkmcnt(0)" ::: "memory");
#pragma unroll
                for (int i = 0; i < 4; ++i) { const int c = lane + 64 * i; *(LAS bf16x8*)(wlds + (c >> 3) * ATT_VSTRIDE + (c & 7) * 16) = vr[i]; *(LAS bf16x8*)(wlds + ATT_KOFF + (c >> 3) * ATT_KSTRIDE + (c & 7) * 16) = kf[i]; }
                if (more) ATT_LOADT(k1, v1, g0_, kt0_);
                asm volatile("s_waitcnt lgkmcnt(0)" ::: "memory");
                const int mq = tq >> csh;
                const int dtop = mq - (ckt * 32 + 4 * hi) - 27;
                const LAS float* lg = lut + (cg == 0 ? att_lbase(0) : (cg == 1 ? att_lbase(1) : att_lbase(2)));
                const int li0 = dtop + (cg == 0 ? att_lpad(0) : (cg == 1 ? att_lpad(1) : att_lpad(2))), lsh = cg == 0 ? att_lshift(0) : (cg == 1 ? att_lshift(1) : att_lshift(2));
                bf16x8 ka[4]; float bia[16]; v4i16_t av[2][4];
#pragma unroll
                for (int s = 0; s < 4; ++s) ka[s] = *(const LAS bf16x8*)(wlds + ATT_KOFF + ql * ATT_KSTRIDE + 32 * s + 16 * hi);
#pragma unroll
                for (int r = 0; r < 16; ++r) { const int li = li0 + 27 - ((r & 3) + 8 * (r >> 2)); bia[r] = lg[li + (li >> lsh)]; }
#pragma unroll
                for (int dt = 0; dt < 2; ++dt)
#pragma unroll
                    for (int j = 0; j < 4; ++j) av[dt][j] = lds_tr16(wlds + tr_off + dt * 64 + 8 * j * ATT_VSTRIDE);
                __builtin_amdgcn_sched_barrier(0);
                f32x16 sacc;
#pragma unroll
                for (int r = 0; r < 16; ++r) sacc[r] = 0.f;
#pragma unroll
                for (int s = 0; s < 4; ++s) sacc = __builtin_amdgcn_mfma_f32_32x32x16_bf16(ka[s], qf[s], sacc, 0, 0, 0);
                if (more && g0_ != qg) { qg = g0_; ATT_LOADQ(qg); }
                float mx = -INFINITY;
#pragma unroll
                for (int r = 0; r < 16; ++r) { sacc[r] += bia[r]; mx = fmaxf(mx, sacc[r]); }
                mx = half_max(mx);
                if (__any(mx > m_run)) {
                    const float m_new = fmaxf(m_run, mx), f = __builtin_amdgcn_exp2f(m_run - m_new);
                    m_run = m_new; l_run *= f;
#pragma unroll
                    for (int r = 0; r < 16; ++r) { o0[r] *= f; o1[r] *= f; }
                }
                float ps = 0.f;
#pragma unroll
                for (int r = 0; r < 16; ++r) { sacc[r] = __builtin_amdgcn_exp2f(sacc[r] - m_run); ps += sacc[r]; }
                l_run += ps;
                u32x4 pw0, pw1;
                pw0.x = cvtpk(sacc[0], sacc[1]); pw0.y = cvtpk(sacc[2], sacc[3]); pw0.z = cvtpk(sacc[4], sacc[5]); pw0.w = cvtpk(sacc[6], sacc[7]);
                pw1.x = cvtpk(sacc[8], sacc[9]); pw1.y = cvtpk(sacc[10], sacc[11]); pw1.z = cvtpk(sacc[12], sacc[13]); pw1.w = cvtpk(sacc[14], sacc[15]);
                const bf16x8 pb0 = __builtin_bit_cast(bf16x8, pw0), pb1 = __builtin_bit_cast(bf16x8, pw1);
                {
                    const bf16x8 va00 = (bf16x8){av[0][0][0], av[0][0][1], av[0][0][2], av[0][0][3], av[0][1][0], av[0][1][1], av[0][1][2], av[0][1][3]};
                    const bf16x8 va01 = (bf16x8){av[0][2][0], av[0][2][1], av[0][2][2], av[0][2][3], av[0][3][0], av[0][3][1], av[0][3][2], av[0][3][3]};
                    const bf16x8 va10 = (bf16x8){av[1][0][0], av[1][0][1], av[1][0][2], av[1][0][3], av[1][1][0], av[1][1][1], av[1][1][2], av[1][1][3]};
                    const bf16x8 va11 = (bf16x8){av[1][2][0], av[1][2][1], av[1][2][2], av[1][2][3], av[1][3][0], av[1][3][1], av[1][3][2], av[1][3][3]};
                    o0 = __builtin_amdgcn_mfma_f32_32x32x16_bf16(va00, pb0, o0, 0, 0, 0); o1 = __builtin_amdgcn_mfma_f32_32x32x16_bf16(va10, pb0, o1, 0, 0, 0);
                    o0 = __builtin_amdgcn_mfma_f32_32x32x16_bf16(va01, pb1, o0, 0, 0, 0); o1 = __builtin_amdgcn_mfma_f32_32x32x16_bf16(va11, pb1, o1, 0, 0, 0);
                }
                if (!more) break;
            }
#undef ATT_LOADT
#undef ATT_LOADQ
#undef ATT_MQ0
#undef ATT_SPAN
#undef ATT_KLO
#undef ATT_KHI
#undef ATT_NEXT
            const float lt = half_sum(l_run);
            if (pass == 0) {
                const float inv = 1.0f / lt;
                LAS unsigned char* xr = xa + tlA * ATT_XS + 8 * hi;
#pragma unroll
                for (int c4 = 0; c4 < 4; ++c4) {
                    u32x2 w0, w1;
                    w0.x = cvtpk(o0[4 * c4] * inv, o0[4 * c4 + 1] * inv); w0.y = cvtpk(o0[4 * c4 + 2] * inv, o0[4 * c4 + 3] * inv);
                    w1.x = cvtpk(o1[4 * c4] * inv, o1[4 * c4 + 1] * inv); w1.y = cvtpk(o1[4 * c4 + 2] * inv, o1[4 * c4 + 3] * inv);
                    *(LAS u32x2*)(xr + 16 * c4) = w0; *(LAS u32x2*)(xr + 64 + 16 * c4) = w1;
                }
                if (hi == 0) xl[tlA] = m_run + __builtin_amdgcn_logf(lt);
                __syncthreads();
            } else {
                const float la = xl[tlB], M = fmaxf(la, m_run), wa = __builtin_amdgcn_exp2f(la - M), wb = __builtin_amdgcn_exp2f(m_run - M), inv = 1.0f / (wa + wb * lt);
                const float ca = wa * inv, cb = wb * inv;
                const LAS unsigned char* xr = xa + tlB * ATT_XS + 8 * hi;
                bf16_t* op = MIX + (rowb + (size_t)tqB) * C::D + 512 + hh * 64 + 4 * hi;
#pragma unroll
                for (int c4 = 0; c4 < 4; ++c4) {
                    const u32x2 a0 = *(const LAS u32x2*)(xr + 16 * c4), a1 = *(const LAS u32x2*)(xr + 64 + 16 * c4);
                    u32x2 w0, w1;
                    w0.x = cvtpk(ca * __uint_as_float(a0.x << 16) + cb * o0[4 * c4], ca * __uint_as_float(a0.x & 0xffff0000u) + cb * o0[4 * c4 + 1]);
                    w0.y = cvtpk(ca * __uint_as_float(a0.y << 16) + cb * o0[4 * c4 + 2], ca * __uint_as_float(a0.y & 0xffff0000u) + cb * o0[4 * c4 + 3]);
                    w1.x = cvtpk(ca * __uint_as_float(a1.x << 16) + cb * o1[4 * c4], ca * __uint_as_float(a1.x & 0xffff0000u) + cb * o1[4 * c4 + 1]);
                    w1.y = cvtpk(ca * __uint_as_float(a1.y << 16) + cb * o1[4 * c4 + 2], ca * __uint_as_float(a1.y & 0xffff0000u) + cb * o1[4 * c4 + 3]);
                    *(u32x2*)(op + 8 * c4) = w0; *(u32x2*)(op + 32 + 8 * c4) = w1;
                }
            }
        }
    }
}
constexpr int MA_VS = 272;
__device__ __forceinline__ void ph_mixA(const bf16_t* __restrict__ ZA, const float* __restrict__ ln_g, const float* __restrict__ ln_b, const bf16_t* __restrict__ WSB, const float* __restrict__ WSUM, const float* __restrict__ bs,
                                        bf16_t* __restrict__ MIX, LAS unsigned char* lds, int wg, int nwg, int tid, int wv) {
    const int lane = tid & 63, fr = lane & 15, fq = lane >> 4;
    for (int item = wg; item < C::T / 64; item += nwg) {
        const int t0 = (item >> 1) * 128, h = item & 1;
        const int gl = wv >> 2, tq = wv & 3, g = 2 * h + gl;
        bf16x8 bfr[2][4]; u32x2 urv[2][4]; f32x4 lgv[4], lbv[4]; float bsv[2], wsum[2];
#pragma unroll
        for (int i = 0; i < 2; ++i) { const int tb = 16 * (tq + 4 * i), nks = ((tb + 15) >> 5) + 1;
#pragma unroll
            for (int ks = 0; ks < 4; ++ks) if (ks < nks) bfr[i][ks] = *(const bf16x8*)(WSB + ((size_t)(g * 128 + tb + fr) * 128 + 32 * ks + 8 * fq));
#pragma unroll
            for (int cb = 0; cb < 4; ++cb) urv[i][cb] = *(const u32x2*)(ZA + (size_t)(t0 + tb + fr) * 512 + g * 64 + cb * 16 + fq * 4);
            bsv[i] = bs[g * 128 + tb + fr]; wsum[i] = WSUM[g * 128 + tb + fr]; }
#pragma unroll
        for (int cb = 0; cb < 4; ++cb) { lgv[cb] = *(const f32x4*)(ln_g + g * 64 + cb * 16 + fq * 4); lbv[cb] = *(const f32x4*)(ln_b + g * 64 + cb * 16 + fq * 4); }
        __syncthreads();
        {
            const int s = tid >> 2, q = tid & 3;
            const u32x4* src = (const u32x4*)(ZA + (size_t)(t0 + s) * 512 + 256 + 64 * q);
            u32x4 raw[8]; float sum = 0.f, sq = 0.f;
#pragma unroll
            for (int i = 0; i < 8; ++i) raw[i] = src[i];
#pragma unroll
            for (int i = 0; i < 8; ++i)
#pragma unroll
                for (int e = 0; e < 4; ++e) { const float a = __uint_as_float(raw[i][e] << 16), b = __uint_as_float(raw[i][e] & 0xffff0000u); sum += a + b; sq += a * a + b * b; }
            sum += swz_xor<1>(sum); sq += swz_xor<1>(sq); sum += swz_xor<2>(sum); sq += swz_xor<2>(sq);
            const float mu = sum * (1.0f / 256.0f), var = fmaxf(sq * (1.0f / 256.0f) - mu * mu, 0.f), rs = rsqrtf(var + C::EPS);
            if ((q >> 1) == h) {
                LAS u32x4* dst = (LAS u32x4*)(lds + s * MA_VS + (q & 1) * 128);
#pragma unroll
                for (int i = 0; i < 8; ++i) { u32x4 w;
#pragma unroll
                    for (int e = 0; e < 4; ++e) w[e] = pk2((__uint_as_float(raw[i][e] << 16) - mu) * rs, (__uint_as_float(raw[i][e] & 0xffff0000u) - mu) * rs);
                    dst[i] = w; }
            }
        }
        __syncthreads();
        LAS unsigned char* trb = lds + (8 * fq + ((lane & 15) >> 2)) * MA_VS + (gl * 64 + (lane & 3) * 4) * 2;
#pragma unroll
        for (int i = 0; i < 2; ++i) {
            const int tb = 16 * (tq + 4 * i), nks = ((tb + 15) >> 5) + 1;
            f32x4 acc[4];
#pragma unroll
            for (int cb = 0; cb < 4; ++cb) acc[cb] = (f32x4){0.f, 0.f, 0.f, 0.f};
#pragma unroll
            for (int ks = 0; ks < 4; ++ks) if (ks < nks) {
#pragma unroll
                for (int cb = 0; cb < 4; ++cb) {
                    const v4i16_t a0 = lds_tr16(trb + ks * 32 * MA_VS + cb * 32), a1 = lds_tr16(trb + (ks * 32 + 4) * MA_VS + cb * 32);
                    const bf16x8 a = (bf16x8){a0[0], a0[1], a0[2], a0[3], a1[0], a1[1], a1[2], a1[3]};
                    acc[cb] = __builtin_amdgcn_mfma_f32_16x16x32_bf16(a, bfr[i][ks], acc[cb], 0, 0, 0);
                }
            }
            const int t = tb + fr;
#pragma unroll
            for (int cb = 0; cb < 4; ++cb) {
                const int ch = g * 64 + cb * 16 + fq * 4;
                const u32x2 ur = urv[i][cb];
                const float u0 = __uint_as_float(ur.x << 16), u1 = __uint_as_float(ur.x & 0xffff0000u), u2 = __uint_as_float(ur.y << 16), u3 = __uint_as_float(ur.y & 0xffff0000u);
                u32x2 w; w.x = pk2(u0 * (lgv[cb][0] * acc[cb][0] + lbv[cb][0] * wsum[i] + bsv[i]), u1 * (lgv[cb][1] * acc[cb][1] + lbv[cb][1] * wsum[i] + bsv[i])); w.y = pk2(u2 * (lgv[cb][2] * acc[cb][2] + lbv[cb][2] * wsum[i] + bsv[i]), u3 * (lgv[cb][3] * acc[cb][3] + lbv[cb][3] * wsum[i] + bsv[i]));
                *(u32x2*)(MIX + (size_t)(t0 + t) * C::D + ch) = w;
            }
        }
    }
    __syncthreads();
}
__device__ __forceinline__ void ph_mixB(const bf16_t* __restrict__ ZB, const float* __restrict__ cw, bf16_t* __restrict__ MIX, int gt, int ngt) {
    for (int idx = gt; idx < C::T * 32; idx += ngt) {
        const int t = idx >> 5, ch = (idx & 31) * 8, s = t & (C::S - 1);
        float acc[8];
#pragma unroll
        for (int e = 0; e < 8; ++e) acc[e] = 0.f;
#pragma unroll
        for (int j = 0; j < 3; ++j) {
            if (s + j - 2 >= 0) {
                const bf16_t* p = ZB + (size_t)(t + j - 2) * 768 + ch;
                const u32x4 cv = *(const u32x4*)(p + 256), xv = *(const u32x4*)(p + 512);
                const f32x4 w0 = *(const f32x4*)(cw + j * 256 + ch), w1 = *(const f32x4*)(cw + j * 256 + ch + 4);
#pragma unroll
                for (int e = 0; e < 4; ++e) {
                    acc[2 * e] += (e < 2 ? w0[2 * e] : w1[2 * e - 4]) * (__uint_as_float(cv[e] << 16) * __uint_as_float(xv[e] << 16));
                    acc[2 * e + 1] += (e < 2 ? w0[2 * e + 1] : w1[2 * e - 3]) * (__uint_as_float(cv[e] & 0xffff0000u) * __uint_as_float(xv[e] & 0xffff0000u));
                }
            }
        }
        const u32x4 bv = *(const u32x4*)(ZB + (size_t)t * 768 + ch);
        u32x4 o;
#pragma unroll
        for (int e = 0; e < 4; ++e) o[e] = pk2(__uint_as_float(bv[e] << 16) * acc[2 * e], __uint_as_float(bv[e] & 0xffff0000u) * acc[2 * e + 1]);
        *(u32x4*)(MIX + (size_t)t * C::D + 256 + ch) = o;
    }
}
constexpr int MD_RS = 144, MD_WAVE_LDS = 32 * MD_RS;
template <int GI> __device__ __forceinline__ void mixD_items(const bf16_t* __restrict__ ZD, const bf16_t* __restrict__ DWT, bf16_t* __restrict__ MIX, LAS unsigned char* wl, int blk0, int nblk, int lane) {
    constexpr int W = 2 << GI;
    const int fr = lane & 15, fq = lane >> 4;
    bf16x8 af[4][2];
#pragma unroll
    for (int eb = 0; eb < 4; ++eb)
#pragma unroll
        for (int ks = 0; ks < 2; ++ks) af[eb][ks] = *(const bf16x8*)(DWT + ((size_t)(GI * 64 + eb * 16 + fr) * 64 + 32 * ks + 8 * fq));
#define MD_LOAD(dst, bb) do { const int tb_ = (bb) * 16, sb_ = tb_ & (C::S - 1); _Pragma("unroll") for (int i = 0; i < 4; ++i) { const int c = lane + 64 * i, j = c >> 3; const int jj = j < 31 ? j : 30; \
        const int off = (sb_ - 15 + jj < 0) ? -sb_ : (jj - 15); dst[i] = *(const u32x4*)(ZD + (size_t)(tb_ + off) * 256 + GI * 64 + (c & 7) * 8); } } while (0)
    u32x4 nx[4];
    if (blk0 < C::T / 16) MD_LOAD(nx, blk0);
    for (int blk = blk0; blk < C::T / 16; blk += nblk) {
        const int tb = blk * 16, sb = tb & (C::S - 1);
        u32x4 cur[4];
#pragma unroll
        for (int i = 0; i < 4; ++i) cur[i] = nx[i];
        if (blk + nblk < C::T / 16) MD_LOAD(nx, blk + nblk);
        asm volatile("s_waitcnt lgkmcnt(0)" ::: "memory");
#pragma unroll
        for (int i = 0; i < 4; ++i) { const int c = lane + 64 * i, j = c >> 3; if (j < 31) *(LAS u32x4*)(wl + j * MD_RS + (c & 7) * 16) = cur[i]; }
        asm volatile("s_waitcnt lgkmcnt(0)" ::: "memory");
        const int s = sb + fr, cnt = (s + 1 < W) ? s + 1 : W; const float inv = 1.0f / (float)cnt;
        bf16x8 yb[2];
#pragma unroll
        for (int ks = 0; ks < 2; ++ks) {
            u32x4 zv[W];
#pragma unroll
            for (int j = 0; j < W; ++j) zv[j] = *(const LAS u32x4*)(wl + (15 + fr - j) * MD_RS + (4 * ks + fq) * 16);
            float sum[8];
#pragma unroll
            for (int e = 0; e < 8; ++e) sum[e] = 0.f;
#pragma unroll
            for (int j = 0; j < W; ++j) { const float wj = j < cnt ? 1.0f : 0.0f;
#pragma unroll
                for (int e = 0; e < 4; ++e) { sum[2 * e] += wj * __uint_as_float(zv[j][e] << 16); sum[2 * e + 1] += wj * __uint_as_float(zv[j][e] & 0xffff0000u); } }
            u32x4 yw;
#pragma unroll
            for (int e = 0; e < 4; ++e) yw[e] = pk2(sum[2 * e] * inv - __uint_as_float(zv[0][e] << 16), sum[2 * e + 1] * inv - __uint_as_float(zv[0][e] & 0xffff0000u));
            yb[ks] = __builtin_bit_cast(bf16x8, yw);
        }
#pragma unroll
        for (int eb = 0; eb < 4; ++eb) {
            f32x4 acc = (f32x4){0.f, 0.f, 0.f, 0.f};
            acc = __builtin_amdgcn_mfma_f32_16x16x32_bf16(af[eb][0], yb[0], acc, 0, 0, 0);
            acc = __builtin_amdgcn_mfma_f32_16x16x32_bf16(af[eb][1], yb[1], acc, 0, 0, 0);
            u32x2 o; o.x = pk2(acc[0], acc[1]); o.y = pk2(acc[2], acc[3]);
            *(u32x2*)(MIX + (size_t)(tb + fr) * C::D + 768 + GI * 64 + eb * 16 + fq * 4) = o;
        }
    }
#undef MD_LOAD
}
__device__ __forceinline__ void ph_mixD(const bf16_t* __restrict__ ZD, const bf16_t* __restrict__ DWT, bf16_t* __restrict__ MIX, LAS unsigned char* wl, int gw, int ngw, int lane) {
    const int gi = gw & 3, blk0 = gw >> 2, nblk = ngw >> 2;
    if (gi == 0) mixD_items<0>(ZD, DWT, MIX, wl, blk0, nblk, lane);
    else if (gi == 1) mixD_items<1>(ZD, DWT, MIX, wl, blk0, nblk, lane);
    else if (gi == 2) mixD_items<2>(ZD, DWT, MIX, wl, blk0, nblk, lane);
    else mixD_items<3>(ZD, DWT, MIX, wl, blk0, nblk, lane);
}
__device__ __forceinline__ void ph_convert_small(const float* __restrict__ a_ws, const float* __restrict__ d_w, bf16_t* __restrict__ WSB, bf16_t* __restrict__ DWT, float* __restrict__ WSUM, int gt, int ngt) {
    for (int i = gt; i < 4 * 128; i += ngt) { const float* wr_ = a_ws + (size_t)i * 128; const int t = i & 127; float a = 0.f; for (int s = 0; s <= t; ++s) a += bf2f((unsigned short)f2bf(wr_[s])); WSUM[i] = a; }
    for (int i = gt; i < 4 * 128 * 128; i += ngt) { const int s = i & 127, t = (i >> 7) & 127; WSB[i] = (bf16_t)(s <= t ? f2bf(a_ws[i]) : 0u); }
    for (int i = gt; i < 4 * 64 * 64; i += ngt) { const int d = i & 63, e = (i >> 6) & 63, gi = i >> 12; DWT[i] = (bf16_t)f2bf(d_w[(gi * 64 + d) * 64 + e]); }
}
__device__ __forceinline__ void build_rstd_table(const float* __restrict__ SSQ, int pm, LAS float* rtab, int tid) {
    const int r = tid >> 1, h = tid & 1;
    const f32x4* p = (const f32x4*)(SSQ + (size_t)(pm * 256 + r) * 16 + h * 8); const f32x4 a = p[0], b = p[1];
    float s = ((a.x + a.y) + (a.z + a.w)) + ((b.x + b.y) + (b.z + b.w));
    s += swz_xor<1>(s);
    if (h == 0) rtab[r] = rsqrtf(s * (1.0f / C::D) + C::EPS);
    __syncthreads();
}

__device__ __forceinline__ bool runs_phase(int lo, int hi, int k) { asm volatile("" : "+s"(lo), "+s"(hi)); return lo <= k && k < hi; }
constexpr int NPHASES = 19;
#ifndef PROBE_DUP_PHASE
#define PROBE_DUP_PHASE -1
#endif
#define NREP(kind) ((kind) == PROBE_DUP_PHASE ? 2 : 1)
struct Args { const float* in[20]; float* out; unsigned char* ws; int ph_lo, ph_hi, li, pad; };
__global__ void __launch_bounds__(512, 2) mk_fwd(Args args) {
    extern __shared__ __attribute__((aligned(16))) unsigned char lds_raw[];
    LAS unsigned char* lds = (LAS unsigned char*)lds_raw;
    const int tid0 = threadIdx.x, wave = __builtin_amdgcn_readfirstlane(tid0 >> 6);
    constexpr int G = 256;
    const int bx = blockIdx.x, vcu0 = (bx % 8) * (G / 8) + bx / 8;
    constexpr int ngw = G * 8, ngt = G * 512;
    unsigned char* ws = args.ws;
    unsigned* ctl = (unsigned*)(ws + C::WS_CTL);
    for (int u = tid0; u < (C::LDS_BYTES - C::LDSCTL_OFF) / 4; u += 512) ((LAS unsigned*)(lds + C::LDSCTL_OFF))[u] = 0u;
    __syncthreads();
    volatile LAS unsigned* MISC = (volatile LAS unsigned*)(lds + C::MISC_OFF);
    XcdBarrier bar = xcd_barrier_post(ctl + C::CW_BAR + args.li * XCD_BAR_WORDS, MISC + 8);
    const int lo = args.ph_lo, hi = args.ph_hi;

    LAS float* scr = (LAS float*)(lds + wave * 16384);
    float* X = args.out;
    float* const WSC = (float*)((unsigned char*)args.out + C::OUT_WSC); float* const XS = WSC + 16384;   unsigned char* const XQ = (unsigned char*)args.out + C::OUT_XQ; unsigned char* const WGQ = (unsigned char*)args.out + C::OUT_WGQ;
    bf16_t* const W2T_L1 = (bf16_t*)((unsigned char*)args.out + 32 * C::MiB);
    int p = 0;
#define RUNS(k) runs_phase(lo, hi, (k))
#define SEAM(k) do { if ((k) + 1 < hi) { xcd_barrier(bar); if (NREP(50) == 2) xcd_barrier(bar); } } while (0)
#define PHASE_BEGIN int lane; asm volatile("v_mbcnt_lo_u32_b32 %0, -1, 0\n\tv_mbcnt_hi_u32_b32 %0, -1, %0" : "=v"(lane)); int vcu = vcu0; asm volatile("" : "+s"(vcu)); const int tid = wave * 64 + lane, gt = vcu * 512 + tid, gw = vcu * 8 + wave; (void)gt; (void)gw; \
    GAS unsigned char* wsg_ = (GAS unsigned char*)ws; asm volatile("" : "+s"(wsg_)); unsigned char* wsp = (unsigned char*)wsg_; (void)wsp
#define P_SSQ ((float*)(wsp + C::WS_SSQ))
#define P_WINT ((bf16_t*)(wsp + C::WS_WIN))
#define P_WOUTT ((bf16_t*)(wsp + C::WS_WOUT))
#define P_WOT ((bf16_t*)(wsp + C::WS_WO))
#define P_W1T ((bf16_t*)(wsp + C::WS_W1))
#define P_W2T ((bf16_t*)(wsp + C::WS_W2))
#define P_XB ((bf16_t*)(wsp + C::WS_XB))
#define P_MIX ((bf16_t*)X)
#define P_ZA ((bf16_t*)(wsp + C::WS_ZA))
#define P_ZB ((bf16_t*)(wsp + C::WS_ZB))
#define P_ZQKV ((bf16_t*)(wsp + C::WS_ZQKV))
#define P_ZD ((bf16_t*)(wsp + C::WS_ZD))
#define P_WSB ((bf16_t*)(wsp + C::WS_WSB))
#define P_DWT ((bf16_t*)(wsp + C::WS_DWT))
#define P_WSUM ((float*)(wsp + C::WS_WSUM))
#define P_PART ((float*)(wsp + C::WS_PART))
#define P_G (wsp + C::WS_G)
#define P_MERGED ((bf16_t*)(wsp + C::WS_MERGED))
#define P_H ((bf16_t*)(wsp + C::WS_H))
    for (int l = 0; l < C::L; ++l) {
        if (l == 0 && RUNS(p)) {
            PHASE_BEGIN;
            _Pragma("unroll 1") for (int rep_ = 0; rep_ < NREP(0); ++rep_) {
            if (rep_) xcd_barrier(bar);
            if (l == 0) ph_prologue(args.in[0], P_XB, P_SSQ, XQ, XS, gw, ngw, lane);
            ConvArgs ca{args.in[2] + (size_t)l * C::D * C::DIN, args.in[1] + l * C::D, args.in[7] + (size_t)l * 256 * C::D, args.in[9] + (size_t)l * 256 * C::D, args.in[11] + (size_t)l * 256 * C::D, args.in[14] + (size_t)l * 256 * C::D,
                        args.in[13] + l * 256, args.in[15] + (size_t)l * C::D * C::D, args.in[17] + (size_t)l * C::D * C::DFF, args.in[16] + l * C::D, args.in[18] + (size_t)l * C::DFF * C::D, P_WINT, P_WOUTT, P_WOT, P_W1T, P_W2T};
            ph_convert(ca, scr, gw, ngw, lane);
            ph_convert_small(args.in[5] + (size_t)l * 4 * 128 * 128, args.in[12] + (size_t)l * 4 * 64 * 64, P_WSB, P_DWT, P_WSUM, gt, ngt);
            }
            SEAM(p);
        }
        ++p;
        if (RUNS(p)) {
            PHASE_BEGIN;
            ph_quant(P_WINT, WGQ, (size_t)C::D, WSC, C::I8_N0, C::DIN, P_XB, P_SSQ, XQ, XS, l > 0, gw, ngw, lane);
            if (NREP(70) == 2) { xcd_barrier(bar); PHASE_BEGIN; ph_quant(P_WINT, WGQ, (size_t)C::D, WSC, C::I8_N0, C::DIN, P_XB, P_SSQ, XQ, XS, l > 0, gw, ngw, lane); }
            SEAM(p);
        }
        ++p;
        if (RUNS(p)) {
            PHASE_BEGIN;
            _Pragma("unroll 1") for (int rep_ = 0; rep_ < NREP(1); ++rep_) {
            if (rep_) xcd_barrier(bar);
            {
                pg8::Gemm g{P_XB, P_WINT, C::T, C::I8_N0, C::D, C::D, C::D}; pg8::StaticOrder S; S.init(C::T, C::I8_N0, G, bx);
                pg8::Unit u0; S.next(0, u0); LAS float* rtab = (LAS float*)(lds + C::RTAB_OFF); build_rstd_table(P_SSQ, u0.pm, rtab, tid);
                pg8::PartOrder S8; S8.init(bx, 10);
                { LAS float* ctab = (LAS float*)(lds + C::CTAB_OFF);
                  float cv[8]; float xv = 0.f;
                  _Pragma("unroll") for (int i_ = 0; i_ < 8; ++i_) cv[i_] = (i_ < S8.cnt && tid < 256) ? WSC[C::I8_N0 + S8.tile(i_) * 256 + tid] : 0.f;
                  if (tid < 256) xv = XS[S8.pm * 256 + tid];
                  _Pragma("unroll") for (int i_ = 0; i_ < 8; ++i_) if (i_ < S8.cnt && tid < 256) ctab[i_ * 256 + tid] = cv[i_];
                  if (tid < 256) ((LAS float*)(lds + C::XTAB_OFF))[tid] = xv; }
                pg8::EpiInproj E{P_SSQ, P_ZA, P_ZB, P_ZQKV, P_ZD, P_G, rtab, u0.pm, wsp};
                pg8::gemm_phase<pg8::EpiInproj, pg8::StaticOrder, true, true>(lds, g, S, E, wave);
            }
            {
                pg8::Gemm g{(const bf16_t*)XQ, (const bf16_t*)(WGQ + (size_t)C::I8_N0 * C::D), C::T, C::DIN - C::I8_N0, C::D / 2, C::D / 2, C::D / 2};
                pg8::PartOrder S8; S8.init(bx, 10);
                pg8::EpiInprojI8 E{P_ZA, P_ZB, P_ZQKV, P_ZD, P_G, (const LAS float*)(lds + C::CTAB_OFF), (const LAS float*)(lds + C::XTAB_OFF), wsp, C::I8_N0 / 256, S8.l0, S8.nl, S8.h0};
                pg8::gemm_phase<pg8::EpiInprojI8, pg8::PartOrder, true, true>(lds, g, S8, E, wave);
            }
            }
            SEAM(p);
        }
        ++p;
        if (RUNS(p)) {
            PHASE_BEGIN;
            _Pragma("unroll 1") for (int rep_ = 0; rep_ < NREP(2); ++rep_) {
            if (rep_) xcd_barrier(bar);
            ph_attn(P_ZQKV, args.in[10], P_MIX, lds, vcu, G, tid, wave);
            if (NREP(20) == 2) { PHASE_BEGIN; ph_attn(P_ZQKV, args.in[10], P_MIX, lds, vcu, G, tid, wave); }
            ph_mixB(P_ZB, args.in[8] + l * 3 * 256, P_MIX, gt, ngt);
            if (NREP(21) == 2) { PHASE_BEGIN; ph_mixB(P_ZB, args.in[8] + l * 3 * 256, P_MIX, gt, ngt); }
            ph_mixD(P_ZD, P_DWT, P_MIX, lds + ATT_W_OFF + wave * ATT_WAVE_LDS, gw, ngw, lane);
            if (NREP(22) == 2) { PHASE_BEGIN; ph_mixD(P_ZD, P_DWT, P_MIX, lds + ATT_W_OFF + wave * ATT_WAVE_LDS, gw, ngw, lane); }
            ph_mixA(P_ZA, args.in[3] + l * 256, args.in[4] + l * 256, P_WSB, P_WSUM, args.in[6] + l * 4 * 128, P_MIX, lds, vcu, G, tid, wave);
            if (NREP(23) == 2) { PHASE_BEGIN; ph_mixA(P_ZA, args.in[3] + l * 256, args.in[4] + l * 256, P_WSB, P_WSUM, args.in[6] + l * 4 * 128, P_MIX, lds, vcu, G, tid, wave); }
            }
            SEAM(p);
        }
        ++p;
        if (RUNS(p)) {
            PHASE_BEGIN;
            _Pragma("unroll 1") for (int rep_ = 0; rep_ < NREP(3); ++rep_) {
            if (rep_) xcd_barrier(bar);
            pg8::gemm_merge_phase(lds, P_MIX, P_WOUTT, P_G, P_MERGED, vcu, G, wave);
            }
            SEAM(p);
        }
        ++p;
        if (RUNS(p)) {
            PHASE_BEGIN;
            pg8::Gemm g{P_MERGED, P_WOT, C::T, C::D, C::D, C::D, C::D}; pg8::StaticOrder S; S.init(C::T, C::D, G, bx);
            pg8::EpiResid E{P_XB, P_SSQ};
            pg8::gemm_phase<pg8::EpiResid, pg8::StaticOrder, false, true>(lds, g, S, E, wave);
            if (NREP(4) == 2) { xcd_barrier(bar); PHASE_BEGIN; pg8::Gemm g2{P_MERGED, P_WOT, C::T, C::D, C::D, C::D, C::D}; pg8::EpiResid E2{(bf16_t*)(wsp + 184 * C::MiB), (float*)(wsp + 216 * C::MiB)};
                pg8::gemm_phase<pg8::EpiResid, pg8::StaticOrder, false, true>(lds, g2, S, E2, wave); }
            SEAM(p);
        }
        ++p;
        if (RUNS(p)) {
            PHASE_BEGIN;
            ph_quant(P_W1T, (unsigned char*)P_W1T, (size_t)C::D * 2, WSC + 8192, 0, C::DFF, P_XB, P_SSQ, XQ, XS, true, gw, ngw, lane);
            SEAM(p);
        }
        ++p;
        if (RUNS(p)) {
            PHASE_BEGIN;
            _Pragma("unroll 1") for (int rep_ = 0; rep_ < NREP(5); ++rep_) {
            if (rep_) xcd_barrier(bar);
            pg8::Gemm g{(const bf16_t*)XQ, P_W1T, C::T, C::DFF, C::D / 2, C::D / 2, C::D}; pg8::StaticOrder S; S.init(C::T, C::DFF, G, bx);
            { LAS float* ctab = (LAS float*)(lds + C::CTAB_OFF);
              float cv[4]; int sl[4]; float xv = 0.f; pg8::Unit u0; S.next(0, u0);
              _Pragma("unroll") for (int i_ = 0; i_ < 4; ++i_) { pg8::Unit ui; const bool ok = S.next(i_, ui); sl[i_] = ok ? (ui.pn >> 2) : -1; cv[i_] = (ok && tid < 256) ? WSC[8192 + ui.pn * 256 + tid] : 0.f; }
              if (tid < 256) xv = XS[u0.pm * 256 + tid];
              _Pragma("unroll") for (int i_ = 0; i_ < 4; ++i_) if (sl[i_] >= 0 && tid < 256) ctab[sl[i_] * 256 + tid] = cv[i_];
              if (tid < 256) ((LAS float*)(lds + C::XTAB_OFF))[tid] = xv; }
            __syncthreads();
            pg8::EpiFF1I8 E{P_H, (const LAS float*)(lds + C::CTAB_OFF), (const LAS float*)(lds + C::XTAB_OFF)};
            pg8::gemm_phase<pg8::EpiFF1I8, pg8::StaticOrder, true, true>(lds, g, S, E, wave);
            }
            SEAM(p);
        }
        ++p;
        if (RUNS(p)) {
            PHASE_BEGIN;
            pg8::Gemm g{P_H, l == 0 ? P_W2T : W2T_L1, C::T, C::D, C::DFF, C::DFF, C::DFF}; pg8::StaticOrder S; S.init(C::T, C::D, G, bx);
            pg8::EpiResid E{P_XB, P_SSQ};
            pg8::gemm_phase<pg8::EpiResid, pg8::StaticOrder, false, true>(lds, g, S, E, wave);
            if (l + 1 < C::L) {
                const int l1 = l + 1;
                PHASE_BEGIN;
                ConvArgs ca{args.in[2] + (size_t)l1 * C::D * C::DIN, args.in[1] + l1 * C::D, args.in[7] + (size_t)l1 * 256 * C::D, args.in[9] + (size_t)l1 * 256 * C::D, args.in[11] + (size_t)l1 * 256 * C::D, args.in[14] + (size_t)l1 * 256 * C::D,
                            args.in[13] + l1 * 256, args.in[15] + (size_t)l1 * C::D * C::D, args.in[17] + (size_t)l1 * C::D * C::DFF, args.in[16] + l1 * C::D, args.in[18] + (size_t)l1 * C::DFF * C::D, P_WINT, P_WOUTT, P_WOT, P_W1T, W2T_L1};
                ph_convert(ca, scr, gw, ngw, lane);
                ph_convert_small(args.in[5] + (size_t)l1 * 4 * 128 * 128, args.in[12] + (size_t)l1 * 4 * 64 * 64, P_WSB, P_DWT, P_WSUM, gt, ngt);
            }
            SEAM(p);
        }
        ++p;
    }
    if (RUNS(p)) { PHASE_BEGIN; ph_final(P_XB, X, args.in[19], P_SSQ, gw, ngw, lane); }
#undef RUNS
#undef SEAM
}

extern "C" void kernel_launch(void* const* d_in, const int* in_sizes, int n_in, void* d_out, int out_size, void* d_ws, size_t ws_size, hipStream_t stream) {
    static int grid = 0;
    if (grid == 0) {
        if (n_in != 20 || out_size != C::T * C::D || ws_size < C::WS_END) { fprintf(stderr, "kernel_launch: unexpected shapes (n_in %d out %d ws %zu)\n", n_in, out_size, ws_size); grid = -1; return; }
        int dev = 0, cus = 0, per_cu = 0;
        if (hipGetDevice(&dev) != hipSuccess || hipDeviceGetAttribute(&cus, hipDeviceAttributeMultiprocessorCount, dev) != hipSuccess) { grid = -1; return; }
        if (hipFuncSetAttribute((const void*)mk_fwd, hipFuncAttributeMaxDynamicSharedMemorySize, C::LDS_BYTES) != hipSuccess) { fprintf(stderr, "kernel_launch: hipFuncSetAttribute failed\n"); grid = -1; return; }
        if (hipOccupancyMaxActiveBlocksPerMultiprocessor(&per_cu, (const void*)mk_fwd, 512, C::LDS_BYTES) != hipSuccess || per_cu < 1) { fprintf(stderr, "kernel_launch: occupancy query says %d blocks per CU\n", per_cu); grid = -1; (void)hipGetLastError(); return; }
        if (cus != 256) { fprintf(stderr, "kernel_launch: built for a 256-CU device, found %d CUs\n", cus); grid = -1; return; }
        grid = cus;
    }
    if (grid < 0) return;
    (void)hipMemsetAsync((char*)d_ws + C::WS_CTL, 0, C::CTL_ZERO_BYTES, stream);
    Args a{};
    for (int i = 0; i < 20; ++i) a.in[i] = (const float*)d_in[i];
    a.out = (float*)d_out; a.ws = (unsigned char*)d_ws;
#ifndef MK_SPLIT
    a.ph_lo = 0; a.ph_hi = NPHASES; a.li = 0;
    hipLaunchKernelGGL(mk_fwd, dim3(grid), dim3(512), C::LDS_BYTES, stream, a);
#else
    for (int p = 0; p < NPHASES; ++p) { a.ph_lo = p; a.ph_hi = p + 1; a.li = p; hipLaunchKernelGGL(mk_fwd, dim3(grid), dim3(512), C::LDS_BYTES, stream, a); }
#endif
}
```

Before: 1.215 ms.

## Stagger GEMM tile/K order across workgroups and cheapen epilogue activations and quantization

Several unrelated tweaks land together. Workgroups now alternate the order of the bf16 and int8 in-projection sub-GEMMs and reverse their tile order, and the residual GEMM rotates its starting K step, all to spread memory traffic across workgroups. The gelu and sigmoid epilogues use exp2/rcp intrinsics, and the int8 and u8 packing uses magic-number float tricks with byte perms. Quantization rows are made contiguous per wave, the gate 1/255 scaling moves out of the inner loop, and the attention pass-0 key loop starts at a rotated offset. Accuracy may shift slightly from the approximate math and the changed packing rounding.

```diff
diff --git a/kernel.hip b/kernel.hip
--- a/kernel.hip
+++ b/kernel.hip
@@ -94,7 +94,7 @@
         if (gq == 0) { l0 = 0; nl = 1; h0 = NL; cnt = 5; } else { l0 = 1 + 3 * (gq - 1); nl = 3; h0 = NL + 4 + 4 * (gq - 1); cnt = 7; } }
     __host__ __device__ int tile(int i) const { return i < nl ? l0 + i : h0 + (i - nl); }
     __host__ __device__ int slot(int pn, int NL) const { return pn < NL ? pn - l0 : nl + pn - h0; }
-    __host__ __device__ bool next(int i, Unit& u) const { if (i >= cnt) return false; u.pm = pm; u.pn = tile(i); u.ko = 0; return true; }
+    __host__ __device__ bool next(int i, Unit& u) const { if (i >= cnt) return false; u.pm = pm; u.pn = tile((((pm >> 3) ^ (pm >> 4)) & 1) ? cnt - 1 - i : i); u.ko = 0; return true; }
     __device__ __forceinline__ void a_ready(const Unit&) const {}
     __device__ __forceinline__ void done(const Unit&) const {}
 };
@@ -102,7 +102,7 @@
 __device__ __forceinline__ unsigned cvt_pk_bf16(float lo, float hi) { unsigned r; asm volatile("v_cvt_pk_bf16_f32 %0, %1, %2" : "=v"(r) : "v"(lo), "v"(hi)); return r; }
 typedef float f32x2 __attribute__((ext_vector_type(2)));
 struct EpiInproj {
-    static constexpr bool PERM = true, AFTER_DRAIN = false, I8 = false; static constexpr int NST = 16;
+    static constexpr bool PERM = true, AFTER_DRAIN = false, I8 = false; static constexpr bool KROT = false; static constexpr int NST = 16;
     const float* SSQ; bf16_t *za, *zb, *zqkv, *zd; unsigned char* g; const PG8_LAS float* rtab; int pm_tab; unsigned char* wsb;
     __device__ __forceinline__ void operator()(const f32x4 (&acc)[2][2][4][2], const Unit& u, int wr, int wc, int fr, int fq) const {
         const int row0 = u.pm * BM + wr * 64 + fr, pn = u.pn;
@@ -141,8 +141,12 @@
                         __builtin_amdgcn_raw_buffer_store_b64((u32x2){lo, hi}, wrs, (unsigned)(goff + (size_t)row * 4096 + col0 + bj * BJS), 0, 16);
                     } else {
                         if (mode == 1) {
-#pragma unroll
-                            for (int e = 0; e < 4; ++e) { v0[e] = gelu_tanh(v0[e]); v1[e] = gelu_tanh(v1[e]); }
+                            const f32x4 p0 = (v0 * v0) * -0.10294324f + -2.3022082f, p1 = (v1 * v1) * -0.10294324f + -2.3022082f;
+                            const f32x4 q0 = p0 * v0, q1 = p1 * v1;
+                            f32x4 r0, r1;
+#pragma unroll
+                            for (int e = 0; e < 4; ++e) { r0[e] = __builtin_amdgcn_rcpf(1.0f + __builtin_amdgcn_exp2f(q0[e])); r1[e] = __builtin_amdgcn_rcpf(1.0f + __builtin_amdgcn_exp2f(q1[e])); }
+                            v0 = v0 * r0; v1 = v1 * r1;
                         }
                         u32x4 w; w.x = cvt_pk_bf16(v0[0], v0[1]); w.y = cvt_pk_bf16(v0[2], v0[3]); w.z = cvt_pk_bf16(v1[0], v1[1]); w.w = cvt_pk_bf16(v1[2], v1[3]);
                         __builtin_amdgcn_raw_buffer_store_b128(w, wrs, (unsigned)(boff + ((size_t)row * ldc + col0 + bj * BJS) * 2), 0, 16);
@@ -152,7 +156,7 @@
     }
 };
 struct EpiInprojI8 {
-    static constexpr bool PERM = true, AFTER_DRAIN = false, I8 = true; static constexpr int NST = 16;
+    static constexpr bool PERM = true, AFTER_DRAIN = false, I8 = true; static constexpr bool KROT = false; static constexpr int NST = 16;
     bf16_t *za, *zb, *zqkv, *zd; unsigned char* g; const PG8_LAS float *ctab, *xtab; unsigned char* wsb; int pn_off, l0, nl, h0;
     __device__ __forceinline__ void operator()(const f32x4 (&acc)[2][2][4][2], const Unit& u, int wr, int wc, int fr, int fq) const {
         const int row0 = u.pm * BM + wr * 64 + fr, pn = u.pn + pn_off;
@@ -170,7 +174,8 @@
         for (int i = 0; i < 8; ++i) xs[i] = xtab[wr * 64 + fr + (i >> 2) * HALF + (i & 3) * 16];
 #pragma unroll
         for (int bj = 0; bj < 2; ++bj) {
-            const PG8_LAS float* cp = ctab + (u.pn < 10 ? u.pn - l0 : nl + u.pn - h0) * 256 + wc * WCS + 8 * fq + bj * BJS; const f32x4 cf0 = *(const PG8_LAS f32x4*)cp * qsc, cf1 = *(const PG8_LAS f32x4*)(cp + 4) * qsc;
+            const PG8_LAS float* cp = ctab + (u.pn < 10 ? u.pn - l0 : nl + u.pn - h0) * 256 + wc * WCS + 8 * fq + bj * BJS; const float cfs = (mode == 2) ? -1.4426950408889634f : qsc;
+            const f32x4 cf0 = *(const PG8_LAS f32x4*)cp * cfs, cf1 = *(const PG8_LAS f32x4*)(cp + 4) * cfs;
 #pragma unroll
             for (int ai = 0; ai < 2; ++ai)
 #pragma unroll
@@ -180,11 +185,17 @@
                     const i32x4 a0 = __builtin_bit_cast(i32x4, acc[ai][bj][m][0]), a1 = __builtin_bit_cast(i32x4, acc[ai][bj][m][1]);
                     const float xf = xs[ai * 4 + m]; f32x4 v0 = __builtin_convertvector(a0, f32x4) * (cf0 * xf), v1 = __builtin_convertvector(a1, f32x4) * (cf1 * xf);
                     if (mode == 2) {
-                        unsigned lo = 0, hi = 0;
-#pragma unroll
-                        for (int e = 0; e < 4; ++e) { lo = __builtin_amdgcn_cvt_pk_u8_f32(__builtin_floorf(sigmoidf_(v0[e]) * 255.0f + 0.5f), e, lo); hi = __builtin_amdgcn_cvt_pk_u8_f32(__builtin_floorf(sigmoidf_(v1[e]) * 255.0f + 0.5f), e, hi); }
+                        f32x4 e0, e1, s0, s1;
+#pragma unroll
+                        for (int e = 0; e < 4; ++e) { e0[e] = __builtin_amdgcn_exp2f(v0[e]); e1[e] = __builtin_amdgcn_exp2f(v1[e]); }
+                        const f32x4 d0 = e0 + 1.0f, d1 = e1 + 1.0f;
+#pragma unroll
+                        for (int e = 0; e < 4; ++e) { s0[e] = __builtin_amdgcn_rcpf(d0[e]); s1[e] = __builtin_amdgcn_rcpf(d1[e]); }
+                        const u32x4 y0 = __builtin_bit_cast(u32x4, s0 * 255.0f + 8388608.0f), y1 = __builtin_bit_cast(u32x4, s1 * 255.0f + 8388608.0f);
+                        const unsigned lo = __builtin_amdgcn_perm(y0[1], y0[0], 0x0c0c0400u) | __builtin_amdgcn_perm(y0[3], y0[2], 0x04000c0cu);
+                        const unsigned hi = __builtin_amdgcn_perm(y1[1], y1[0], 0x0c0c0400u) | __builtin_amdgcn_perm(y1[3], y1[2], 0x04000c0cu);
                         typedef unsigned u32x2 __attribute__((ext_vector_type(2)));
-                        __builtin_amdgcn_raw_buffer_store_b64((u32x2){lo, hi}, wrs, (unsigned)(goff + (size_t)row * 4096 + col0 + bj * BJS), 0, 16);
+                        __builtin_amdgcn_raw_buffer_store_b64((u32x2){lo, hi}, wrs, (unsigned)(goff + (size_t)row * 4096 + col0 + bj * BJS), 0, 0);
                     } else {
                         if (mode == 1) {
 #pragma unroll
@@ -199,7 +210,7 @@
     }
 };
 struct EpiFF1 {
-    static constexpr bool PERM = true, AFTER_DRAIN = false, I8 = false; static constexpr int NST = 16;
+    static constexpr bool PERM = true, AFTER_DRAIN = false, I8 = false; static constexpr bool KROT = false; static constexpr int NST = 16;
     const float* SSQ; bf16_t* H; const PG8_LAS float* rtab; int pm_tab;
     __device__ __forceinline__ void operator()(const f32x4 (&acc)[2][2][4][2], const Unit& u, int wr, int wc, int fr, int fq) const {
         const int row0 = u.pm * BM + wr * 64 + fr, col0 = u.pn * BM + wc * WCS + 8 * fq;
@@ -231,7 +242,7 @@
     }
 };
 struct EpiFF1I8 {
-    static constexpr bool PERM = true, AFTER_DRAIN = false, I8 = true; static constexpr int NST = 16;
+    static constexpr bool PERM = true, AFTER_DRAIN = false, I8 = true; static constexpr bool KROT = false; static constexpr int NST = 16;
     bf16_t* H; const PG8_LAS float *ctab, *xtab;
     __device__ __forceinline__ void operator()(const f32x4 (&acc)[2][2][4][2], const Unit& u, int wr, int wc, int fr, int fq) const {
         const int row0 = u.pm * BM + wr * 64 + fr, col0 = u.pn * BM + wc * WCS + 8 * fq;
@@ -258,7 +269,7 @@
     }
 };
 struct EpiResid {
-    static constexpr bool PERM = true, AFTER_DRAIN = false, I8 = false; static constexpr int NST = 0;
+    static constexpr bool PERM = true, AFTER_DRAIN = false, I8 = false; static constexpr bool KROT = true; static constexpr int NST = 0;
     bf16_t* XB; float* SSQ;
     __device__ __forceinline__ void operator()(const f32x4 (&acc)[2][2][4][2], const Unit& u, int wr, int wc, int fr, int fq) const {
         const int row0 = u.pm * BM + wr * 64 + fr, col0 = u.pn * BM + wc * WCS + 8 * fq;
@@ -336,12 +347,14 @@
                 for (int n = 0; n < 2; ++n) acc[a][b][m][n] = (f32x4){0.f, 0.f, 0.f, 0.f};
     bf16x8 At[4][2], B0[2][2], B1[2][2];
     const char* cA = (const char*)g.A + (size_t)cur.pm * tstepA + (size_t)cur.ko * 2; const char* cB = (const char*)g.Bt + (size_t)cur.pn * tstepB + (size_t)cur.ko * 2;
+    int t0 = 0; if constexpr (Epi::KROT) t0 = ((cur.pm >> 3) & 1) ? nt / 2 : 0;
+    const char* cA0 = cA + (size_t)t0 * kstep; const char* cB0 = cB + (size_t)t0 * kstep;
     S.a_ready(cur);
     if constexpr (SP2) {
-        PG8_STAGE(PG8_SB(0, 0), cB, voffB); PG8_STAGE(PG8_SB(0, 1), cB + hstepB, voffB); PG8_STAGE(PG8_SA(0, 0), cA, voffA); PG8_STAGE(PG8_SA(0, 1), cA + hstepA, voffA);
+        PG8_STAGE(PG8_SB(0, 0), cB0, voffB); PG8_STAGE(PG8_SB(0, 1), cB0 + hstepB, voffB); PG8_STAGE(PG8_SA(0, 0), cA0, voffA); PG8_STAGE(PG8_SA(0, 1), cA0 + hstepA, voffA);
         if (wr == 1) PG8_BAR;
         PG8_WAIT_V(2); PG8_BAR;
-        PG8_STAGE(PG8_SB(1, 0), cB + kstep, voffB); PG8_STAGE(PG8_SA(1, 0), cA + kstep, voffA); PG8_STAGE(PG8_SB(1, 1), cB + hstepB + kstep, voffB);
+        PG8_STAGE(PG8_SB(1, 0), cB0 + kstep, voffB); PG8_STAGE(PG8_SA(1, 0), cA0 + kstep, voffA); PG8_STAGE(PG8_SB(1, 1), cB0 + hstepB + kstep, voffB);
         PG8_WAIT_V(6); PG8_BAR;
     } else {
         PG8_STAGE(PG8_SB(0, 0), cB, voffB); PG8_STAGE(PG8_SA(0, 0), cA, voffA); PG8_STAGE(PG8_SB(0, 1), cB + hstepB, voffB); PG8_STAGE(PG8_SA(0, 1), cA + hstepA, voffA);
@@ -355,8 +368,9 @@
         const char* nA = has_next ? (const char*)g.A + (size_t)nxt.pm * tstepA + (size_t)nxt.ko * 2 : cA; const char* nB = has_next ? (const char*)g.Bt + (size_t)nxt.pn * tstepB + (size_t)nxt.ko * 2 : cB;
         for (int t = 0; t < nt; t += 2) {
             const bool last = (t == nt - 2);
-            const char* a1 = cA + (size_t)(t + 1) * kstep;
-            const char* a2 = last ? nA : cA + (size_t)(t + 2) * kstep; const char* b2 = last ? nB : cB + (size_t)(t + 2) * kstep;
+            const int k0_ = (t + t0) & (nt - 1), k2_ = (t + 2 + t0) & (nt - 1);
+            const char* a1 = cA + (size_t)(k0_ + 1) * kstep;
+            const char* a2 = last ? nA : cA + (size_t)k2_ * kstep; const char* b2 = last ? nB : cB + (size_t)k2_ * kstep;
             const char* a3 = a2 + kstep; const char* b3 = b2 + kstep;
             if (last && has_next) S.a_ready(nxt);
             if constexpr (SP2) {
@@ -494,8 +508,8 @@
                     const u32x2 gb = gv[ai][m];
 #pragma unroll
                     for (int q = 0; q < 4; ++q) {
-                        tot[ai][m][0][q] += (float)((gb.x >> (8 * q)) & 255u) * (1.0f / 255.0f) * acc[ai][m][0][q];
-                        tot[ai][m][1][q] += (float)((gb.y >> (8 * q)) & 255u) * (1.0f / 255.0f) * acc[ai][m][1][q];
+                        tot[ai][m][0][q] += (float)((gb.x >> (8 * q)) & 255u) * acc[ai][m][0][q];
+                        tot[ai][m][1][q] += (float)((gb.y >> (8 * q)) & 255u) * acc[ai][m][1][q];
                     }
                     acc[ai][m][0] = (f32x4){0.f, 0.f, 0.f, 0.f}; acc[ai][m][1] = (f32x4){0.f, 0.f, 0.f, 0.f};
                 }
@@ -505,7 +519,7 @@
         for (int ai = 0; ai < 2; ++ai)
 #pragma unroll
             for (int m = 0; m < 4; ++m) {
-                const f32x4 v0 = tot[ai][m][0], v1 = tot[ai][m][1];
+                const f32x4 v0 = tot[ai][m][0] * (1.0f / 255.0f), v1 = tot[ai][m][1] * (1.0f / 255.0f);
                 u32x4 w; w.x = cvt_pk_bf16(v0[0], v0[1]); w.y = cvt_pk_bf16(v0[2], v0[3]); w.z = cvt_pk_bf16(v1[0], v1[1]); w.w = cvt_pk_bf16(v1[2], v1[3]);
                 *(u32x4*)(O + (size_t)(r0e + ai * HALF + m * 16) * C::D + col0) = w;
                 tot[ai][m][0] = (f32x4){0.f, 0.f, 0.f, 0.f}; tot[ai][m][1] = (f32x4){0.f, 0.f, 0.f, 0.f};
@@ -602,8 +616,9 @@
 typedef unsigned u32x2 __attribute__((ext_vector_type(2)));
 
 __device__ __forceinline__ unsigned q8pack(float a, float b, float c, float d, float s) {
-    const int qa = (int)__builtin_rintf(fminf(fmaxf(a * s, -127.f), 127.f)), qb = (int)__builtin_rintf(fminf(fmaxf(b * s, -127.f), 127.f)), qc = (int)__builtin_rintf(fminf(fmaxf(c * s, -127.f), 127.f)), qd = (int)__builtin_rintf(fminf(fmaxf(d * s, -127.f), 127.f));
-    return (unsigned)(qa & 255) | ((unsigned)(qb & 255) << 8) | ((unsigned)(qc & 255) << 16) | ((unsigned)(qd & 255) << 24);
+    const float M = 12582912.0f;
+    const unsigned ya = __float_as_uint(__builtin_fmaf(a, s, M)), yb = __float_as_uint(__builtin_fmaf(b, s, M)), yc = __float_as_uint(__builtin_fmaf(c, s, M)), yd = __float_as_uint(__builtin_fmaf(d, s, M));
+    return __builtin_amdgcn_perm(yb, ya, 0x0c0c0400u) | __builtin_amdgcn_perm(yd, yc, 0x04000c0cu);
 }
 __device__ __forceinline__ void ph_prologue(const float* __restrict__ x, bf16_t* __restrict__ XB, float* __restrict__ SSQ, unsigned char* __restrict__ XQ, float* __restrict__ XS, int gw, int ngw, int lane) {
     for (int row = gw; row < C::T; row += ngw) {
@@ -644,23 +659,23 @@
 }
 __device__ __forceinline__ void ph_quant(const bf16_t* __restrict__ W, unsigned char* __restrict__ Q, const size_t qstride, float* __restrict__ SC, const int n0, const int n1,
                                          const bf16_t* __restrict__ XB, const float* __restrict__ SSQ, unsigned char* __restrict__ XQ, float* __restrict__ XS, const bool do_x, int gw, int ngw, int lane) {
-    for (int n = n0 + gw; n < n1; n += 2 * ngw) {
-        const bool two = n + ngw < n1;
-        const u32x4* s0 = (const u32x4*)(W + (size_t)n * C::D) + 2 * lane; const u32x4* s1 = (const u32x4*)(W + (size_t)(two ? n + ngw : n) * C::D) + 2 * lane;
+    for (int n = n0 + 2 * gw; n < n1; n += 2 * ngw) {
+        const bool two = n + 1 < n1;
+        const u32x4* s0 = (const u32x4*)(W + (size_t)n * C::D) + 2 * lane; const u32x4* s1 = (const u32x4*)(W + (size_t)(two ? n + 1 : n) * C::D) + 2 * lane;
         const u32x4 a0 = s0[0], b0 = s0[1], a1 = s1[0], b1 = s1[1];
         u32x4 o0, o1; const float m0 = quant_row(a0, b0, o0), m1 = quant_row(a1, b1, o1);
         *((u32x4*)(Q + (size_t)n * qstride) + lane) = o0;
         if (lane == 0) SC[n] = m0 * (1.0f / 127.0f);
-        if (two) { *((u32x4*)(Q + (size_t)(n + ngw) * qstride) + lane) = o1; if (lane == 0) SC[n + ngw] = m1 * (1.0f / 127.0f); }
-    }
-    if (do_x) for (int row = gw; row < C::T; row += 4 * ngw) {
+        if (two) { *((u32x4*)(Q + (size_t)(n + 1) * qstride) + lane) = o1; if (lane == 0) SC[n + 1] = m1 * (1.0f / 127.0f); }
+    }
+    if (do_x) for (int row = 4 * gw; row < C::T; row += 4 * ngw) {
         u32x4 a[4], b[4]; float rstd[4];
 #pragma unroll
-        for (int r = 0; r < 4; ++r) { const int rr = (row + r * ngw < C::T) ? row + r * ngw : row; const u32x4* src = (const u32x4*)(XB + (size_t)rr * C::D) + 2 * lane; a[r] = src[0]; b[r] = src[1]; rstd[r] = row_rstd16(SSQ, rr); }
+        for (int r = 0; r < 4; ++r) { const int rr = (row + r < C::T) ? row + r : row; const u32x4* src = (const u32x4*)(XB + (size_t)rr * C::D) + 2 * lane; a[r] = src[0]; b[r] = src[1]; rstd[r] = row_rstd16(SSQ, rr); }
 #pragma unroll
         for (int r = 0; r < 4; ++r) {
             u32x4 o; const float amx = quant_row(a[r], b[r], o);
-            if (row + r * ngw < C::T) { *((u32x4*)(XQ + (size_t)(row + r * ngw) * C::D) + lane) = o; if (lane == 0) XS[row + r * ngw] = amx * (1.0f / 127.0f) * rstd[r]; }
+            if (row + r < C::T) { *((u32x4*)(XQ + (size_t)(row + r) * C::D) + lane) = o; if (lane == 0) XS[row + r] = amx * (1.0f / 127.0f) * rstd[r]; }
         }
     }
 }
@@ -769,8 +784,11 @@
 #define ATT_KLO(gg) (((ATT_MQ0(gg) - 128) > 0 ? (ATT_MQ0(gg) - 128) : 0) >> 5)
 #define ATT_KHI(gg) ((ATT_MQ0(gg) + ATT_SPAN(gg)) >> 5)
             const int gend = pass == 0 ? 1 : 3;
-#define ATT_NEXT(gv, kv) do { if ((gv) < gend) { if ((kv) < ATT_KHI(gv)) ++(kv); else { ++(gv); if ((gv) < gend) (kv) = ATT_KLO(gv); } } } while (0)
+            int leftA = ATT_KHI(0) - ATT_KLO(0);
+#define ATT_NEXT(gv, kv) do { if ((gv) < gend) { if (pass == 0) { if (leftA > 0) { --leftA; (kv) = ((kv) < ATT_KHI(0)) ? (kv) + 1 : ATT_KLO(0); } else (gv) = gend; } \
+                else if ((kv) < ATT_KHI(gv)) ++(kv); else { ++(gv); if ((gv) < gend) (kv) = ATT_KLO(gv); } } } while (0)
             int g0_ = pass == 0 ? 0 : 1, kt0_ = ATT_KLO(g0_);
+            if (pass == 0) { const int k6_ = ((ATT_KLO(0) + 5) / 6) * 6; if (k6_ <= ATT_KHI(0)) kt0_ = k6_; }
             int qg = g0_;
             ATT_LOADQ(qg);
             ATT_LOADT(k1, v1, g0_, kt0_);
@@ -1118,7 +1136,7 @@
             _Pragma("unroll 1") for (int rep_ = 0; rep_ < NREP(1); ++rep_) {
             if (rep_) xcd_barrier(bar);
             {
-                pg8::Gemm g{P_XB, P_WINT, C::T, C::I8_N0, C::D, C::D, C::D}; pg8::StaticOrder S; S.init(C::T, C::I8_N0, G, bx);
+                pg8::StaticOrder S; S.init(C::T, C::I8_N0, G, bx);
                 pg8::Unit u0; S.next(0, u0); LAS float* rtab = (LAS float*)(lds + C::RTAB_OFF); build_rstd_table(P_SSQ, u0.pm, rtab, tid);
                 pg8::PartOrder S8; S8.init(bx, 10);
                 { LAS float* ctab = (LAS float*)(lds + C::CTAB_OFF);
@@ -1127,14 +1145,19 @@
                   if (tid < 256) xv = XS[S8.pm * 256 + tid];
                   _Pragma("unroll") for (int i_ = 0; i_ < 8; ++i_) if (i_ < S8.cnt && tid < 256) ctab[i_ * 256 + tid] = cv[i_];
                   if (tid < 256) ((LAS float*)(lds + C::XTAB_OFF))[tid] = xv; }
-                pg8::EpiInproj E{P_SSQ, P_ZA, P_ZB, P_ZQKV, P_ZD, P_G, rtab, u0.pm, wsp};
-                pg8::gemm_phase<pg8::EpiInproj, pg8::StaticOrder, true, true>(lds, g, S, E, wave);
-            }
-            {
-                pg8::Gemm g{(const bf16_t*)XQ, (const bf16_t*)(WGQ + (size_t)C::I8_N0 * C::D), C::T, C::DIN - C::I8_N0, C::D / 2, C::D / 2, C::D / 2};
-                pg8::PartOrder S8; S8.init(bx, 10);
-                pg8::EpiInprojI8 E{P_ZA, P_ZB, P_ZQKV, P_ZD, P_G, (const LAS float*)(lds + C::CTAB_OFF), (const LAS float*)(lds + C::XTAB_OFF), wsp, C::I8_N0 / 256, S8.l0, S8.nl, S8.h0};
-                pg8::gemm_phase<pg8::EpiInprojI8, pg8::PartOrder, true, true>(lds, g, S8, E, wave);
+                __syncthreads();
+                int odd_ = (u0.pm >> 3) & 1; asm volatile("" : "+s"(odd_));
+                _Pragma("unroll 1") for (int part_ = 0; part_ < 2; ++part_) {
+                    if ((part_ ^ odd_) == 0) {
+                        pg8::Gemm g{P_XB, P_WINT, C::T, C::I8_N0, C::D, C::D, C::D};
+                        pg8::EpiInproj E{P_SSQ, P_ZA, P_ZB, P_ZQKV, P_ZD, P_G, rtab, u0.pm, wsp};
+                        pg8::gemm_phase<pg8::EpiInproj, pg8::StaticOrder, true, true>(lds, g, S, E, wave);
+                    } else {
+                        pg8::Gemm g{(const bf16_t*)XQ, (const bf16_t*)(WGQ + (size_t)C::I8_N0 * C::D), C::T, C::DIN - C::I8_N0, C::D / 2, C::D / 2, C::D / 2};
+                        pg8::EpiInprojI8 E{P_ZA, P_ZB, P_ZQKV, P_ZD, P_G, (const LAS float*)(lds + C::CTAB_OFF), (const LAS float*)(lds + C::XTAB_OFF), wsp, C::I8_N0 / 256, S8.l0, S8.nl, S8.h0};
+                        pg8::gemm_phase<pg8::EpiInprojI8, pg8::PartOrder, true, true>(lds, g, S8, E, wave);
+                    }
+                }
             }
             }
             SEAM(p);
```

Measured after the change: 1.141 ms (median of 2 runs). 1.07x faster.
